# Kernel tuning notes

Hardware: AMD Instinct MI355X
Metric: run time of the kernel (lower is better)

## Reference

```python
"""Hybrid decoder trunk: DEPTH layers of a Hymba-style parallel-head-group block.

Each layer is macaron-style:
  x += 0.5 * g0 * SwiGLU(adaRMSNorm0(x))
  x += g1 * W_out[ concat( DilatedAttn(h1), ShortGatedConv(h1) ) ],  h1 = adaRMSNorm1(x)
  x += 0.5 * g2 * SwiGLU(adaRMSNorm2(x))
where adaRMSNorm_i(x) = RMSNorm(x) * (1 + scale_i(c)) + shift_i(c) and (shift, scale, gate)
come from a per-layer linear map of silu(c).
One combined input projection feeds both mixers: q|k|v for the attention head group and
B|C|u for the short-conv channel group.
Dilated attention (LongNet mixture of dilations, causal, NoPE, QK-norm): every attention
head evaluates three branches (window, dilation) in {(128,1),(512,4),(2048,16)}; query t
attends to t, t-d, t-2d, ... down to t-window (keys gathered by stride via a residue-class
reshape, then a banded 128-block sliding window). Branch outputs are combined with weights
proportional to their softmax denominators.
Short conv: y = B * conv3(C * u), causal depthwise width-3 convolution over positions.

Inputs:  x (BATCH, SEQ, D_MODEL), c (BATCH, D_MODEL), stacked per-layer weights.
Output:  (BATCH, SEQ, D_MODEL).
"""
import jax, jax.numpy as jnp
from jax import lax

D_MODEL = 1024
BATCH = 4
SEQ = 8192
DEPTH = 2

ATTN_WIDTH = D_MODEL // 2
HEAD_DIM = 64
N_ATTN_HEADS = ATTN_WIDTH // HEAD_DIM
CONV_WIDTH = D_MODEL - ATTN_WIDTH
CONV_K = 3
DILATED_BRANCHES = ((128, 1), (512, 4), (2048, 16))
BLOCK = 128
D_FF = 2816
N_SUB = 3
N_MOD = 3
IN_COLS = 3 * ATTN_WIDTH + 3 * CONV_WIDTH
EPS = 1e-6
NEG = -1e30


def _rmsnorm(x, g):
    xf = x.astype(jnp.float32)
    y = xf * lax.rsqrt(jnp.mean(xf * xf, axis=-1, keepdims=True) + EPS)
    return (y * g.astype(jnp.float32)).astype(x.dtype)


def _band_attention(q, k, v, span):
    """Causal sliding window over a (strided) sequence: query i sees keys i-span..i.
    q, k, v: (N, L, H, hd), L a multiple of BLOCK, span <= BLOCK.
    Returns normalised output (N, L, H, hd) and log softmax denominator (N, L, H) in f32."""
    n, L, h, hd = q.shape
    nb = L // BLOCK
    qb = q.reshape(n, nb, BLOCK, h, hd)
    kb = k.reshape(n, nb, BLOCK, h, hd)
    vb = v.reshape(n, nb, BLOCK, h, hd)
    zk = jnp.zeros_like(kb[:, :1])
    k2 = jnp.concatenate([jnp.concatenate([zk, kb[:, :-1]], axis=1), kb], axis=2)
    v2 = jnp.concatenate([jnp.concatenate([zk, vb[:, :-1]], axis=1), vb], axis=2)
    s = jnp.einsum('nbqhd,nbkhd->nbhqk', qb, k2).astype(jnp.float32) * (hd ** -0.5)
    qi = jnp.arange(BLOCK)[:, None] + BLOCK
    kj = jnp.arange(2 * BLOCK)[None, :]
    dist = qi - kj
    band = (dist >= 0) & (dist <= span)
    blk = jnp.arange(nb)[:, None, None]
    mask = band[None] & ((blk > 0) | (kj[None] >= BLOCK))
    s = jnp.where(mask[None, :, None], s, NEG)
    m = jnp.max(s, axis=-1, keepdims=True)
    p = jnp.exp(s - m)
    l = jnp.sum(p, axis=-1, keepdims=True)
    o = jnp.einsum('nbhqk,nbkhd->nbqhd', (p / l).astype(v.dtype), v2)
    lse = (m + jnp.log(l))[..., 0]
    return o.reshape(n, L, h, hd), lse.transpose(0, 1, 3, 2).reshape(n, L, h)


def _dilated_branch(q, k, v, window, dilation):
    """Query t attends to t - j*dilation, j = 0..window/dilation. Keys gathered by stride:
    positions t = m*dilation + r are regrouped by residue r, giving a dense sliding window
    on each strided subsequence."""
    b, s, h, hd = q.shape
    L = s // dilation
    Lp = -(-L // BLOCK) * BLOCK

    def to_res(t):
        t = t.reshape(b, L, dilation, h, hd).transpose(0, 2, 1, 3, 4).reshape(b * dilation, L, h, hd)
        return jnp.pad(t, ((0, 0), (0, Lp - L), (0, 0), (0, 0)))

    o, lse = _band_attention(to_res(q), to_res(k), to_res(v), window // dilation)
    o = o[:, :L].reshape(b, dilation, L, h, hd).transpose(0, 2, 1, 3, 4).reshape(b, s, h, hd)
    lse = lse[:, :L].reshape(b, dilation, L, h).transpose(0, 2, 1, 3).reshape(b, s, h)
    return o, lse


def _dilated_attention(q, k, v):
    outs, lses = [], []
    for window, dilation in DILATED_BRANCHES:
        o, lse = _dilated_branch(q, k, v, window, dilation)
        outs.append(o)
        lses.append(lse)
    wts = jax.nn.softmax(jnp.stack(lses, axis=-1), axis=-1)
    return jnp.einsum('bshr,rbshd->bshd', wts.astype(q.dtype), jnp.stack(outs, axis=0))


def _short_conv(u, w, bias):
    """Causal depthwise conv, width CONV_K: y[t] = sum_k w[k] u[t-CONV_K+1+k]."""
    y = lax.conv_general_dilated(
        u, w[:, None, :].astype(u.dtype), window_strides=(1,),
        padding=((CONV_K - 1, 0),), dimension_numbers=('NWC', 'WIO', 'NWC'),
        feature_group_count=u.shape[-1])
    return y + bias


def _swiglu(h, w1, w2):
    g, up = jnp.split(h @ w1, 2, axis=-1)
    return (jax.nn.silu(g) * up) @ w2


def _mixer(h, w_in, q_g, k_g, conv_w, conv_b, w_out):
    b, s, _ = h.shape
    A, C = ATTN_WIDTH, CONV_WIDTH
    proj = h @ w_in
    q, k, v, gb, gc, u = jnp.split(proj, [A, 2 * A, 3 * A, 3 * A + C, 3 * A + 2 * C], axis=-1)
    q = _rmsnorm(q.reshape(b, s, N_ATTN_HEADS, HEAD_DIM), q_g)
    k = _rmsnorm(k.reshape(b, s, N_ATTN_HEADS, HEAD_DIM), k_g)
    v = v.reshape(b, s, N_ATTN_HEADS, HEAD_DIM)
    y_attn = _dilated_attention(q, k, v).reshape(b, s, A)
    y_conv = gb * _short_conv(gc * u, conv_w, conv_b)
    return jnp.concatenate([y_attn, y_conv], axis=-1) @ w_out


def setup_inputs(seed: int = 0) -> dict:
    key = jax.random.key(seed)
    ks = jax.random.split(key, 14)
    D = D_MODEL
    nrm = jax.random.normal
    return {
        "x": nrm(ks[0], (BATCH, SEQ, D), jnp.float32),
        "c": nrm(ks[1], (BATCH, D), jnp.float32),
        "w_ada": nrm(ks[2], (DEPTH, D, N_SUB * N_MOD * D), jnp.float32) * (0.5 * D ** -0.5),
        "b_ada": nrm(ks[3], (DEPTH, N_SUB * N_MOD * D), jnp.float32) * 0.02,
        "norm_g": 1.0 + 0.02 * nrm(ks[4], (DEPTH, N_SUB, D), jnp.float32),
        "w_in": nrm(ks[5], (DEPTH, D, IN_COLS), jnp.float32) * D ** -0.5,
        "q_norm_g": 1.0 + 0.02 * nrm(ks[6], (DEPTH, HEAD_DIM), jnp.float32),
        "k_norm_g": 1.0 + 0.02 * nrm(ks[7], (DEPTH, HEAD_DIM), jnp.float32),
        "conv_w": nrm(ks[8], (DEPTH, CONV_K, CONV_WIDTH), jnp.float32) * CONV_K ** -0.5,
        "conv_b": nrm(ks[9], (DEPTH, CONV_WIDTH), jnp.float32) * 0.02,
        "w_out": nrm(ks[10], (DEPTH, D, D), jnp.float32) * D ** -0.5,
        "ffn_w1": nrm(ks[11], (DEPTH, 2, D, 2 * D_FF), jnp.float32) * D ** -0.5,
        "ffn_w2": nrm(ks[12], (DEPTH, 2, D_FF, D), jnp.float32) * D_FF ** -0.5,
    }


def reference(x, c, w_ada, b_ada, norm_g, w_in, q_norm_g, k_norm_g, conv_w, conv_b,
              w_out, ffn_w1, ffn_w2):
    b = x.shape[0]
    for layer in range(DEPTH):
        mod = (jax.nn.silu(c) @ w_ada[layer] + b_ada[layer]).reshape(b, N_SUB, N_MOD, D_MODEL)
        shift = mod[:, :, 0, None, :]
        scale = mod[:, :, 1, None, :]
        gate = mod[:, :, 2, None, :]

        def ada(z, i):
            return _rmsnorm(z, norm_g[layer, i]) * (1.0 + scale[:, i]) + shift[:, i]

        x = x + 0.5 * gate[:, 0] * _swiglu(ada(x, 0), ffn_w1[layer, 0], ffn_w2[layer, 0])
        x = x + gate[:, 1] * _mixer(ada(x, 1), w_in[layer], q_norm_g[layer], k_norm_g[layer],
                                    conv_w[layer], conv_b[layer], w_out[layer])
        x = x + 0.5 * gate[:, 2] * _swiglu(ada(x, 2), ffn_w1[layer, 1], ffn_w2[layer, 1])
    return x
```

## Files before the change

### kernel.hip

```cpp
#include <hip/hip_runtime.h>
#include <hip/hip_cooperative_groups.h>
#include <cstdio>
#include <cstdint>
namespace cg = cooperative_groups;
namespace pg8 {
#define PG8_LAS __attribute__((address_space(3)))
typedef unsigned short bf16_t;
typedef short bf16x8 __attribute__((ext_vector_type(8)));
typedef float f32x4 __attribute__((ext_vector_type(4)));
typedef unsigned u32x4 __attribute__((ext_vector_type(4)));
constexpr int BM = 256, BK = 64, HALF = 128, HTB = HALF * BK * 2  , STAGE_BYTES = 8 * HTB, NXCD = 8, WGM = 8;

__host__ __device__ __forceinline__ int lds_byte(int r, int c) { const int st = (r >> 4) * 2 + (c >> 5), rr = r & 15, cc = c & 31, ob = rr * 64 + cc * 2; return st * 1024 + (ob ^ (((ob >> 9) & 1) << 5)); }
__host__ __device__ __forceinline__ void stage_rc(int b, int& R, int& C) { const int st = b / 1024, sb = b % 1024, swz = sb ^ (((sb >> 9) & 1) << 5); R = (st >> 1) * 16 + swz / 64; C = (st & 1) * 32 + (swz % 64) / 2; }
__host__ __device__ __forceinline__ int perm32(int rho) { const int n = rho >> 4, i = rho & 15; return 8 * (i >> 2) + 4 * n + (i & 3); }

struct Unit { int pm, pn; };
struct Gemm { const bf16_t* A; const bf16_t* Bt; int M, N, K; };

struct StaticOrder {
    int nM, nN, nwg, G, c;
    __host__ __device__ void init(int M, int N, int G_, int c_) { nM = M / BM; nN = N / BM; nwg = nM * nN; G = G_; c = c_; }
    __host__ __device__ bool next(int i, Unit& u) const {
        const long L = (long)i * G + c; if (L >= nwg) return false;
        int wgid = (int)L; { const int q = nwg / NXCD, r = nwg % NXCD, xcd = wgid % NXCD, off = wgid / NXCD; wgid = (xcd < r ? xcd * (q + 1) : r * (q + 1) + (xcd - r) * q) + off; }
        const int nig = WGM * nN, gid = wgid / nig, fm = gid * WGM, gsz = (nM - fm) < WGM ? (nM - fm) : WGM;
        u.pm = fm + ((wgid % nig) % gsz); u.pn = (wgid % nig) / gsz; return true;
    }
    __device__ __forceinline__ void a_ready(const Unit&) const {}
    __device__ __forceinline__ void done(const Unit&) const {}
};

typedef unsigned u32x2 __attribute__((ext_vector_type(2)));
__device__ __forceinline__ unsigned cvt_pk_bf16(float lo, float hi) { typedef float f2 __attribute__((ext_vector_type(2))); typedef __bf16 b2 __attribute__((ext_vector_type(2)));
    f2 v = {lo, hi}; b2 b = __builtin_convertvector(v, b2); return __builtin_bit_cast(unsigned, b); }
__device__ __forceinline__ float silu_f(float g) { return g * __builtin_amdgcn_rcpf(1.0f + __builtin_amdgcn_exp2f(-1.4426950408889634f * g)); }

struct EpiSwiglu {
    static constexpr bool PERM = true, AFTER_DRAIN = false;
    bf16_t* O; int ldc;
    const float* rss; const float* sw;
    __device__ __forceinline__ void operator()(const f32x4 (&acc)[2][2][4][2], const Unit& u, int wr, int wc, int fr, int fq) const {
        const int row0 = u.pm * BM + wr * 64 + fr, col0 = u.pn * HALF + wc * 32 + 8 * fq;
        const float* swp = sw + (size_t)((u.pm * BM) >> 13) * (2 * 2816) + u.pn * BM + wc * 32 + 8 * fq;
        f32x4 sv[2][2];
#pragma unroll
        for (int bj = 0; bj < 2; ++bj)
#pragma unroll
            for (int n = 0; n < 2; ++n) sv[bj][n] = *(const f32x4*)(swp + bj * HALF + 4 * n);
#pragma unroll
        for (int ai = 0; ai < 2; ++ai)
#pragma unroll
            for (int m = 0; m < 4; ++m) {
                const float rs = __builtin_amdgcn_rsqf(rss[row0 + ai * HALF + m * 16] * (1.0f / 1024.0f) + 1e-6f);
                const f32x4 g0 = acc[ai][0][m][0] * rs + sv[0][0], g1 = acc[ai][0][m][1] * rs + sv[0][1], u0 = acc[ai][1][m][0] * rs + sv[1][0], u1 = acc[ai][1][m][1] * rs + sv[1][1];
                u32x4 w;
                w.x = cvt_pk_bf16(silu_f(g0[0]) * u0[0], silu_f(g0[1]) * u0[1]); w.y = cvt_pk_bf16(silu_f(g0[2]) * u0[2], silu_f(g0[3]) * u0[3]);
                w.z = cvt_pk_bf16(silu_f(g1[0]) * u1[0], silu_f(g1[1]) * u1[1]); w.w = cvt_pk_bf16(silu_f(g1[2]) * u1[2], silu_f(g1[3]) * u1[3]);
                *(u32x4*)(O + (size_t)(row0 + ai * HALF + m * 16) * ldc + col0) = w;
            }
    }
};
struct EpiWin {
    static constexpr bool PERM = true, AFTER_DRAIN = false;
    bf16_t* O; int ldc; bf16_t* QKV; const float* qg; const float* kg; float qscale; const float* rss; const float* sw;
    __device__ __forceinline__ void operator()(const f32x4 (&acc)[2][2][4][2], const Unit& u, int wr, int wc, int fr, int fq) const {
        const int row0 = u.pm * BM + wr * 64 + fr, col0 = u.pn * BM + wc * 64 + 8 * fq;
        const int kind = u.pn < 2 ? 1 : (u.pn < 4 ? 2 : 0);
        f32x4 gv[2][2];
#pragma unroll
        for (int bj = 0; bj < 2; ++bj)
#pragma unroll
            for (int n = 0; n < 2; ++n) gv[bj][n] = kind ? *(const f32x4*)((kind == 1 ? qg : kg) + 32 * bj + 8 * fq + 4 * n) : (f32x4){1.f, 1.f, 1.f, 1.f};
        const float ks = kind == 1 ? qscale : 1.0f;
        const float* swp = sw + (size_t)((u.pm * BM) >> 13) * (2 * 2816) + u.pn * BM + wc * 32 + 8 * fq;
        f32x4 sv[2][2];
#pragma unroll
        for (int bj = 0; bj < 2; ++bj)
#pragma unroll
            for (int n = 0; n < 2; ++n) sv[bj][n] = *(const f32x4*)(swp + bj * HALF + 4 * n);
#pragma unroll
        for (int ai = 0; ai < 2; ++ai)
#pragma unroll
            for (int m = 0; m < 4; ++m) {
                const float rn = __builtin_amdgcn_rsqf(rss[row0 + ai * HALF + m * 16] * (1.0f / 1024.0f) + 1e-6f);
                f32x4 hv[2][2];
#pragma unroll
                for (int bj = 0; bj < 2; ++bj)
#pragma unroll
                    for (int n = 0; n < 2; ++n) hv[bj][n] = acc[ai][bj][m][n] * rn + sv[bj][n];
                float rs = 1.0f;
                if (kind) {
                    float ss = 0.f;
#pragma unroll
                    for (int bj = 0; bj < 2; ++bj)
#pragma unroll
                        for (int n = 0; n < 2; ++n) { const f32x4 x = hv[bj][n]; ss += (x[0] * x[0] + x[1] * x[1]) + (x[2] * x[2] + x[3] * x[3]); }
                    ss += __shfl_xor(ss, 16); ss += __shfl_xor(ss, 32);
                    rs = ks * __builtin_amdgcn_rsqf(ss * (1.0f / 64.0f) + 1e-6f);
                }
                const int row = row0 + ai * HALF + m * 16;
                bf16_t* rowp = u.pn < 6 ? QKV + ((size_t)(((u.pn >> 1) * 4 + (row >> 13)) * 8 + (u.pn & 1) * 4 + wc) * 8192 + (row & 8191)) * 64 + 8 * fq
                                        : O + (size_t)row * ldc + (col0 - 1536);
#pragma unroll
                for (int bj = 0; bj < 2; ++bj) {
                    const f32x4 v0 = hv[bj][0] * (gv[bj][0] * rs), v1 = hv[bj][1] * (gv[bj][1] * rs);
                    u32x4 w; w.x = cvt_pk_bf16(v0[0], v0[1]); w.y = cvt_pk_bf16(v0[2], v0[3]); w.z = cvt_pk_bf16(v1[0], v1[1]); w.w = cvt_pk_bf16(v1[2], v1[3]);
                    *(u32x4*)(rowp + 32 * bj) = w;
                }
            }
    }
};
struct EpiResid {
    static constexpr bool PERM = false, AFTER_DRAIN = false;
    struct P { const float* xin; float* out; const float* gate; bf16_t* xg; float* rss; const float* ng; const float* nmod; float gs; int has; };
    const PG8_LAS P* pp;
    __device__ __forceinline__ void operator()(const f32x4 (&acc)[2][2][4][2], const Unit& u, int wr, int wc, int fr, int fq) const {
        const float* xin = pp->xin; float* out = pp->out; const float* gate = pp->gate; bf16_t* xg = pp->xg; float* rss = pp->rss; const float* ng = pp->ng; const float* nmod = pp->nmod;
        const float gs = pp->gs; const int has = pp->has;
        const int b = (u.pm * BM) >> 13;
        const float* gp = gate + (size_t)b * 9216;
        const int row0 = u.pm * BM + wr * 64 + fr, col0 = u.pn * BM + wc * 32 + 4 * fq;
        f32x4 gv[2][2], Gn[2][2];
#pragma unroll
        for (int bj = 0; bj < 2; ++bj)
#pragma unroll
            for (int n = 0; n < 2; ++n) { gv[bj][n] = *(const f32x4*)(gp + col0 + bj * HALF + n * 16) * gs;
                Gn[bj][n] = *(const f32x4*)(ng + col0 + bj * HALF + n * 16) * (*(const f32x4*)(nmod + (size_t)b * 9216 + 1024 + col0 + bj * HALF + n * 16) + 1.0f); }
#pragma unroll
        for (int ai = 0; ai < 2; ++ai)
#pragma unroll
            for (int m = 0; m < 4; ++m) { const int row = row0 + ai * HALF + m * 16; const size_t off = (size_t)row * 1024 + col0; float ss = 0.f;
#pragma unroll
                for (int bj = 0; bj < 2; ++bj)
#pragma unroll
                    for (int n = 0; n < 2; ++n) { const f32x4 xv = *(const f32x4*)(xin + off + bj * HALF + n * 16); const f32x4 o = xv + gv[bj][n] * acc[ai][bj][m][n];
                        *(f32x4*)(out + off + bj * HALF + n * 16) = o;
                        if (has) { const f32x4 y = o * Gn[bj][n]; u32x2 w; w.x = cvt_pk_bf16(y[0], y[1]); w.y = cvt_pk_bf16(y[2], y[3]); *(u32x2*)(xg + off + bj * HALF + n * 16) = w;
                            ss += (o[0] * o[0] + o[1] * o[1]) + (o[2] * o[2] + o[3] * o[3]); } }
                if (has) { ss += __shfl_xor(ss, 16); ss += __shfl_xor(ss, 32);
                    if (fq == 0) __hip_atomic_fetch_add(rss + row, ss, __ATOMIC_RELAXED, __HIP_MEMORY_SCOPE_AGENT); } }
    }
};
template <class Epi, class Sched, bool ALIGN_EPI = false, bool SP2 = false>
__device__ __forceinline__ void gemm_phase(PG8_LAS unsigned char* lds, const int tid, const Gemm g, const Sched& S, const Epi& E) {
    const int wid = __builtin_amdgcn_readfirstlane(tid >> 6), lane = tid & 63, wr = wid >> 2, wc = wid & 3, fr = lane & 15, fq = lane >> 4;
    const int K = g.K, nt = K / BK;
    unsigned voffA[2], voffB[2];
#pragma unroll
    for (int i = 0; i < 2; ++i) { int R, C; stage_rc(tid * 16 + i * 8192, R, C); const int Rb = Epi::PERM ? ((R & ~31) + perm32(R & 31)) : R;
        voffA[i] = (unsigned)(R * K + C) * 2u; voffB[i] = (unsigned)(Rb * K + C) * 2u; }
    const size_t kstep = (size_t)(BK * 2);
    const size_t hstep = (size_t)HALF * K * 2;
    const size_t tstep = 2 * hstep;
    const unsigned ldsw = (unsigned)wid * 1024u;
    const int aoff = lds_byte(wr * 64 + fr, fq * 8), boff = lds_byte(wc * 32 + fr, fq * 8);
#define PG8_SA(b, h) (((b) * 2 + (h)) * HTB)
#define PG8_SB(b, h) ((4 + (b) * 2 + (h)) * HTB)
#define PG8_STAGE(bufoff, gbase, voff) do { _Pragma("unroll") for (int _i = 0; _i < 2; ++_i) \
        __builtin_amdgcn_global_load_lds((const unsigned*)((const char*)(gbase) + (voff)[_i]), (PG8_LAS unsigned*)(lds + (bufoff) + ldsw + _i * 8192), 16, 0, 0); } while (0)
#define PG8_LDA(dst, b, h) do { _Pragma("unroll") for (int m = 0; m < 4; ++m) _Pragma("unroll") for (int k = 0; k < 2; ++k) dst[m][k] = *(const PG8_LAS bf16x8*)(lds + PG8_SA(b, h) + aoff + m * 2048 + k * 1024); } while (0)
#define PG8_LDB(dst, b, h) do { _Pragma("unroll") for (int n = 0; n < 2; ++n) _Pragma("unroll") for (int k = 0; k < 2; ++k) dst[n][k] = *(const PG8_LAS bf16x8*)(lds + PG8_SB(b, h) + boff + n * 2048 + k * 1024); } while (0)
#define PG8_MMA(ai, bj, At, Bt) do { __builtin_amdgcn_s_setprio(1); _Pragma("unroll") for (int m = 0; m < 4; ++m) _Pragma("unroll") for (int n = 0; n < 2; ++n) _Pragma("unroll") for (int k = 0; k < 2; ++k) \
        acc[ai][bj][m][n] = __builtin_amdgcn_mfma_f32_16x16x32_bf16(Bt[n][k], At[m][k], acc[ai][bj][m][n], 0, 0, 0); __builtin_amdgcn_s_setprio(0); } while (0)
#define PG8_WAIT_V(n) asm volatile("s_waitcnt vmcnt(" #n ")" ::: "memory")
#define PG8_WAIT_L(n) asm volatile("s_waitcnt lgkmcnt(" #n ")" ::: "memory")
#define PG8_BAR __builtin_amdgcn_s_barrier()
#define PG8_SCHED __builtin_amdgcn_sched_barrier(0)
    Unit cur, nxt; int ui = 0;
    if (!S.next(0, cur)) return;
    f32x4 acc[2][2][4][2];
#pragma unroll
    for (int a = 0; a < 2; ++a)
#pragma unroll
        for (int b = 0; b < 2; ++b)
#pragma unroll
            for (int m = 0; m < 4; ++m)
#pragma unroll
                for (int n = 0; n < 2; ++n) acc[a][b][m][n] = (f32x4){0.f, 0.f, 0.f, 0.f};
    bf16x8 At[4][2], B0[2][2], B1[2][2];
    const char* cA = (const char*)g.A + (size_t)cur.pm * tstep; const char* cB = (const char*)g.Bt + (size_t)cur.pn * tstep;
    S.a_ready(cur);
    if constexpr (SP2) {
        PG8_STAGE(PG8_SB(0, 0), cB, voffB); PG8_STAGE(PG8_SB(0, 1), cB + hstep, voffB); PG8_STAGE(PG8_SA(0, 0), cA, voffA); PG8_STAGE(PG8_SA(0, 1), cA + hstep, voffA);
        if (wr == 1) PG8_BAR;
        PG8_WAIT_V(2); PG8_BAR;
        PG8_STAGE(PG8_SB(1, 0), cB + kstep, voffB); PG8_STAGE(PG8_SA(1, 0), cA + kstep, voffA); PG8_STAGE(PG8_SB(1, 1), cB + hstep + kstep, voffB);
        PG8_WAIT_V(6); PG8_BAR;
    } else {
        PG8_STAGE(PG8_SB(0, 0), cB, voffB); PG8_STAGE(PG8_SA(0, 0), cA, voffA); PG8_STAGE(PG8_SB(0, 1), cB + hstep, voffB); PG8_STAGE(PG8_SA(0, 1), cA + hstep, voffA);
        if (wr == 1) PG8_BAR;
        PG8_WAIT_V(4); PG8_BAR;
        PG8_STAGE(PG8_SB(1, 0), cB + kstep, voffB); PG8_STAGE(PG8_SA(1, 0), cA + kstep, voffA); PG8_STAGE(PG8_SB(1, 1), cB + hstep + kstep, voffB);
        PG8_WAIT_V(6); PG8_BAR;
    }
    for (;;) {
        const bool has_next = S.next(ui + 1, nxt);
        const char* nA = has_next ? (const char*)g.A + (size_t)nxt.pm * tstep : cA; const char* nB = has_next ? (const char*)g.Bt + (size_t)nxt.pn * tstep : cB;
        for (int t = 0; t < nt; t += 2) {
            const bool last = (t == nt - 2);
            const char* a1 = cA + (size_t)(t + 1) * kstep;
            const char* a2 = last ? nA : cA + (size_t)(t + 2) * kstep; const char* b2 = last ? nB : cB + (size_t)(t + 2) * kstep;
            const char* a3 = a2 + kstep; const char* b3 = b2 + kstep;
            if (last && has_next) S.a_ready(nxt);
            if constexpr (SP2) {
            PG8_LDB(B0, 0, 0); PG8_LDB(B1, 0, 1); PG8_SCHED; PG8_LDA(At, 0, 0); PG8_STAGE(PG8_SA(1, 1), a1 + hstep, voffA);
            PG8_WAIT_V(8); PG8_WAIT_L(0); PG8_BAR; PG8_MMA(0, 0, At, B0); PG8_MMA(0, 1, At, B1); PG8_BAR; PG8_SCHED;
            PG8_LDA(At, 0, 1); PG8_STAGE(PG8_SB(0, 0), b2, voffB); PG8_STAGE(PG8_SB(0, 1), b2 + hstep, voffB); PG8_STAGE(PG8_SA(0, 0), a2, voffA);
            PG8_WAIT_V(8); PG8_WAIT_L(0); PG8_BAR; PG8_MMA(1, 0, At, B0); PG8_MMA(1, 1, At, B1); PG8_BAR; PG8_SCHED;
            PG8_LDB(B0, 1, 0); PG8_LDB(B1, 1, 1); PG8_SCHED; PG8_LDA(At, 1, 0); PG8_STAGE(PG8_SA(0, 1), a2 + hstep, voffA);
            PG8_WAIT_V(8); PG8_WAIT_L(0); PG8_BAR; PG8_MMA(0, 0, At, B0); PG8_MMA(0, 1, At, B1); PG8_BAR; PG8_SCHED;
            PG8_LDA(At, 1, 1); PG8_STAGE(PG8_SB(1, 0), b3, voffB); PG8_STAGE(PG8_SB(1, 1), b3 + hstep, voffB); PG8_STAGE(PG8_SA(1, 0), a3, voffA);
            PG8_WAIT_V(8); PG8_WAIT_L(0); PG8_BAR; PG8_MMA(1, 0, At, B0); PG8_MMA(1, 1, At, B1); PG8_BAR; PG8_SCHED;
            } else {
            PG8_LDB(B0, 0, 0); PG8_SCHED; PG8_LDA(At, 0, 0); PG8_STAGE(PG8_SA(1, 1), a1 + hstep, voffA);
            PG8_WAIT_L(8); PG8_BAR; PG8_WAIT_L(0); PG8_MMA(0, 0, At, B0); PG8_BAR; PG8_SCHED;
            PG8_LDB(B1, 0, 1); PG8_STAGE(PG8_SB(0, 0), b2, voffB);
            PG8_BAR; PG8_WAIT_L(0); PG8_MMA(0, 1, At, B1); PG8_BAR;
            PG8_LDA(At, 0, 1); PG8_STAGE(PG8_SA(0, 0), a2, voffA);
            PG8_BAR; PG8_WAIT_L(0); PG8_MMA(1, 0, At, B0); PG8_BAR; PG8_SCHED;
            PG8_STAGE(PG8_SB(0, 1), b2 + hstep, voffB);
            PG8_WAIT_V(6); PG8_BAR; PG8_MMA(1, 1, At, B1); PG8_BAR;
            PG8_LDB(B0, 1, 0); PG8_SCHED; PG8_LDA(At, 1, 0); PG8_STAGE(PG8_SA(0, 1), a2 + hstep, voffA);
            PG8_WAIT_L(8); PG8_BAR; PG8_WAIT_L(0); PG8_MMA(0, 0, At, B0); PG8_BAR; PG8_SCHED;
            PG8_LDB(B1, 1, 1); PG8_STAGE(PG8_SB(1, 0), b3, voffB);
            PG8_BAR; PG8_WAIT_L(0); PG8_MMA(0, 1, At, B1); PG8_BAR;
            PG8_LDA(At, 1, 1); PG8_STAGE(PG8_SA(1, 0), a3, voffA);
            PG8_BAR; PG8_WAIT_L(0); PG8_MMA(1, 0, At, B0); PG8_BAR; PG8_SCHED;
            PG8_STAGE(PG8_SB(1, 1), b3 + hstep, voffB);
            PG8_WAIT_V(6); PG8_BAR; PG8_MMA(1, 1, At, B1); PG8_BAR;
            }
        }
        if constexpr (ALIGN_EPI) { if (wr == 0) PG8_BAR; }
        if constexpr (!Epi::AFTER_DRAIN) { E(acc, cur, wr, wc, fr, fq); S.done(cur); }
        if (!has_next) break;
#pragma unroll
        for (int a = 0; a < 2; ++a)
#pragma unroll
            for (int b = 0; b < 2; ++b)
#pragma unroll
                for (int m = 0; m < 4; ++m)
#pragma unroll
                    for (int n = 0; n < 2; ++n) acc[a][b][m][n] = (f32x4){0.f, 0.f, 0.f, 0.f};
        cur = nxt; cA = nA; cB = nB; ++ui;
        if constexpr (ALIGN_EPI) { if (wr == 1) PG8_BAR; }
    }
    PG8_WAIT_V(0);
    if constexpr (!ALIGN_EPI) { if (wr == 0) PG8_BAR; }
    PG8_BAR;
    if constexpr (Epi::AFTER_DRAIN) { E.fused(acc, cur, wr, wc, fr, fq, lds, wid, lane); S.done(cur); }
#undef PG8_SA
#undef PG8_SB
#undef PG8_STAGE
#undef PG8_LDA
#undef PG8_LDB
#undef PG8_MMA
#undef PG8_WAIT_V
#undef PG8_WAIT_L
#undef PG8_BAR
#undef PG8_SCHED
}
}

#define LAS __attribute__((address_space(3)))
typedef unsigned short bf16_t;
typedef short bf16x8 __attribute__((ext_vector_type(8)));
typedef short s16x4 __attribute__((ext_vector_type(4)));
typedef float f32x4 __attribute__((ext_vector_type(4)));
typedef float f32x16 __attribute__((ext_vector_type(16)));
typedef unsigned u32x4 __attribute__((ext_vector_type(4)));
typedef unsigned u32x2 __attribute__((ext_vector_type(2)));
constexpr int DM = 1024, NB = 4, SEQ = 8192, DEPTH = 2, FF = 2816, NH = 8, HD = 64, AW = 512, INC = 3072, MODW = 9216;
constexpr int M = NB * SEQ;
constexpr float EPS = 1e-6f;
constexpr float QSCALE = 0.125f * 1.4426950408889634f;
constexpr float NEGBIG = -1e30f;
constexpr int NWAVES = 8, NTHR = 512;
constexpr size_t MiB = 1u << 20;
constexpr size_t WS_MOD = 0;
constexpr size_t WS_W = 2 * MiB;
constexpr size_t W1_BYTES = (size_t)2 * FF * DM * 2, W2_BYTES = (size_t)DM * FF * 2, WIN_BYTES = (size_t)INC * DM * 2, WOUT_BYTES = (size_t)DM * DM * 2;
constexpr size_t LW_W1 = 0, LW_W2 = 2 * W1_BYTES, LW_WIN = LW_W2 + 2 * W2_BYTES, LW_WOUT = LW_WIN + WIN_BYTES, LW_BYTES = LW_WOUT + WOUT_BYTES;
static_assert(WS_W + DEPTH * LW_BYTES <= 88 * MiB, "weights");
constexpr size_t WS_H = 88 * MiB;
constexpr size_t WS_YC = 152 * MiB;
constexpr size_t WS_ACT = 216 * MiB;
constexpr size_t WS_QKV = WS_ACT + 96 * MiB;
constexpr size_t WS_O23 = 408 * MiB;
constexpr size_t WS_LSE = 472 * MiB;
constexpr size_t WS_CTL = 474 * MiB, CTL_BYTES = 16384;
constexpr int NSW = 2 * FF;
constexpr size_t WS_SW = WS_CTL + CTL_BYTES, SW_BYTES = (size_t)DEPTH * 3 * NB * NSW * 4;
constexpr size_t WS_RSS = WS_SW + SW_BYTES, RSS_BYTES = (size_t)DEPTH * 3 * M * 4;
constexpr size_t ZERO_BYTES = CTL_BYTES + SW_BYTES + RSS_BYTES;
constexpr size_t WS_ST = 476 * MiB;
static_assert(WS_CTL + ZERO_BYTES <= WS_ST, "zeroed region");
constexpr size_t WS_END = 477 * MiB;
constexpr int RING_BYTES = 131072, WSCR_OFF = RING_BYTES, MISC_OFF = RING_BYTES + NWAVES * 512, LDS_BYTES = MISC_OFF + 256;

__device__ __forceinline__ float bf_lo(unsigned u) { return __uint_as_float(u << 16); }
__device__ __forceinline__ float bf_hi(unsigned u) { return __uint_as_float(u & 0xffff0000u); }
__device__ __forceinline__ float wave_sum(float v) {
#pragma unroll
    for (int o = 1; o < 64; o <<= 1) v += __shfl_xor(v, o);
    return v;
}
using pg8::cvt_pk_bf16;

struct In { const float *x, *c, *w_ada, *b_ada, *norm_g, *w_in, *q_g, *k_g, *conv_w, *conv_b, *w_out, *w1, *w2; };

__device__ __forceinline__ void mod_phase(const In& I, unsigned char* ws, LAS unsigned char* lds, int tid, int lane, int wave) {
    LAS float* sc = (LAS float*)(lds + 69632);
    LAS float* red = (LAS float*)(lds + 69632 + 16384);
    float* mod = (float*)(ws + WS_MOD); float* ST = (float*)(ws + WS_ST);
    for (int i = tid; i < NB * DM; i += NTHR) { const float v = I.c[i]; sc[i] = v / (1.0f + __expf(-v)); }
    __syncthreads();
    for (int it = blockIdx.x; it < DEPTH * (MODW / 64); it += gridDim.x) {
        const int l = it / (MODW / 64), j0 = (it % (MODW / 64)) * 64;
        const float* wp = I.w_ada + (size_t)l * DM * MODW + j0 + lane;
        float a0 = 0.f, a1 = 0.f, a2 = 0.f, a3 = 0.f; const int k0 = wave * 128;
#pragma unroll 8
        for (int k = k0; k < k0 + 128; ++k) { const float w = wp[(size_t)k * MODW]; a0 += sc[k] * w; a1 += sc[DM + k] * w; a2 += sc[2 * DM + k] * w; a3 += sc[3 * DM + k] * w; }
        red[(wave * 4 + 0) * 64 + lane] = a0; red[(wave * 4 + 1) * 64 + lane] = a1; red[(wave * 4 + 2) * 64 + lane] = a2; red[(wave * 4 + 3) * 64 + lane] = a3;
        __syncthreads();
        if (tid < 256) { const int b = tid >> 6, cl = tid & 63; float s = 0.f;
#pragma unroll
            for (int w = 0; w < 8; ++w) s += red[(w * 4 + b) * 64 + cl];
            const int j = j0 + cl; const float v = s + I.b_ada[(size_t)l * MODW + j];
            mod[(size_t)(l * NB + b) * MODW + j] = v;
            const int sub = j / 3072, jj = j % 3072; if (jj < DM) ST[((size_t)(l * 3 + sub) * DM + jj) * NB + b] = v; }
        __syncthreads();
    }
}
__device__ __forceinline__ void transpose_item(const float* W, int K, int N, bf16_t* WT, int k0, int src_n0, int dst_n0, LAS float* scr, int lane, const float* st, float* sw) {
#pragma unroll 8
    for (int i = 0; i < 32; ++i) { const int kk = 2 * i + (lane >> 5); scr[kk * 33 + (lane & 31)] = W[(size_t)(k0 + kk) * N + src_n0 + (lane & 31)]; }
    asm volatile("s_waitcnt lgkmcnt(0)" ::: "memory");
    const int c = lane & 7;
#pragma unroll
    for (int j = 0; j < 4; ++j) { const int n = (lane >> 3) + 8 * j; const LAS float* s = scr + (8 * c) * 33 + n;
        u32x4 o; o.x = cvt_pk_bf16(s[0 * 33], s[1 * 33]); o.y = cvt_pk_bf16(s[2 * 33], s[3 * 33]); o.z = cvt_pk_bf16(s[4 * 33], s[5 * 33]); o.w = cvt_pk_bf16(s[6 * 33], s[7 * 33]);
        *(u32x4*)(WT + (size_t)(dst_n0 + n) * K + k0 + 8 * c) = o; }
    if (st) { const int n = lane & 31, hf = lane >> 5; f32x4 a4 = {0.f, 0.f, 0.f, 0.f};
#pragma unroll 8
        for (int i = 0; i < 32; ++i) { const int kk = hf * 32 + i; a4 += *(const f32x4*)(st + (size_t)(k0 + kk) * NB) * scr[kk * 33 + n]; }
#pragma unroll
        for (int b = 0; b < 4; ++b) a4[b] += __shfl_xor(a4[b], 32);
        if (hf == 0) {
#pragma unroll
            for (int b = 0; b < 4; ++b) __hip_atomic_fetch_add(sw + (size_t)b * NSW + dst_n0 + n, a4[b], __ATOMIC_RELAXED, __HIP_MEMORY_SCOPE_AGENT); } }
    asm volatile("s_waitcnt lgkmcnt(0)" ::: "memory");
}
__device__ __forceinline__ void weights_phase(const In& I, unsigned char* ws, LAS unsigned char* lds, int tid, int lane, int wave) {
    LAS float* scr = (LAS float*)(lds + wave * 8448);
    const int gw = blockIdx.x * NWAVES + wave, NGW = gridDim.x * NWAVES;
    const float* ST = (const float*)(ws + WS_ST); float* SW = (float*)(ws + WS_SW);
    constexpr int I_W1 = (DM / 64) * (2 * FF / 32), I_W2 = (FF / 64) * (DM / 32), I_WIN = (DM / 64) * (INC / 32), I_WOUT = (DM / 64) * (DM / 32);
    constexpr int I_LAYER = 2 * I_W1 + 2 * I_W2 + I_WIN + I_WOUT;
    for (int it = gw; it < DEPTH * I_LAYER; it += NGW) {
        const int l = it / I_LAYER; int r = it % I_LAYER;
        unsigned char* lw = ws + WS_W + (size_t)l * LW_BYTES;
        if (r < 2 * I_W1) { const int f = r / I_W1; r %= I_W1; const int nblk = 2 * FF / 32, kb = r / nblk, nb = r % nblk, n0 = nb * 32;
            const int pn = n0 >> 8, bj = (n0 >> 7) & 1, i = n0 & 127, sub = 2 * f;
            transpose_item(I.w1 + (size_t)(l * 2 + f) * DM * 2 * FF, DM, 2 * FF, (bf16_t*)(lw + LW_W1 + f * W1_BYTES), kb * 64, bj * FF + 128 * pn + i, n0, scr, lane,
                           ST + (size_t)(l * 3 + sub) * DM * NB, SW + (size_t)(l * 3 + sub) * NB * NSW); continue; }
        r -= 2 * I_W1;
        if (r < 2 * I_W2) { const int f = r / I_W2; r %= I_W2; const int nblk = DM / 32, kb = r / nblk, nb = r % nblk;
            transpose_item(I.w2 + (size_t)(l * 2 + f) * FF * DM, FF, DM, (bf16_t*)(lw + LW_W2 + f * W2_BYTES), kb * 64, nb * 32, nb * 32, scr, lane, nullptr, nullptr); continue; }
        r -= 2 * I_W2;
        if (r < I_WIN) { const int nblk = INC / 32, kb = r / nblk, nb = r % nblk, n0 = nb * 32; const int pn = n0 >> 8, bj = (n0 >> 7) & 1, wc = (n0 >> 5) & 3;
            transpose_item(I.w_in + (size_t)l * DM * INC, DM, INC, (bf16_t*)(lw + LW_WIN), kb * 64, 256 * pn + 64 * wc + 32 * bj, n0, scr, lane,
                           ST + (size_t)(l * 3 + 1) * DM * NB, SW + (size_t)(l * 3 + 1) * NB * NSW); continue; }
        r -= I_WIN;
        { const int nblk = DM / 32, kb = r / nblk, nb = r % nblk;
            transpose_item(I.w_out + (size_t)l * DM * DM, DM, DM, (bf16_t*)(lw + LW_WOUT), kb * 64, nb * 32, nb * 32, scr, lane, nullptr, nullptr); }
    }
    const float* mod = (const float*)(ws + WS_MOD); bf16_t* XG = (bf16_t*)(ws + WS_H); float* RSS = (float*)(ws + WS_RSS);
    for (int chunk = gw; chunk < M / 16; chunk += NGW) {
        const int row0 = chunk * 16, b = row0 >> 13;
        const float* mp = mod + (size_t)b * MODW;
        f32x4 G[4];
#pragma unroll
        for (int j = 0; j < 4; ++j) { const int c = 4 * lane + 256 * j; G[j] = *(const f32x4*)(I.norm_g + c) * (*(const f32x4*)(mp + DM + c) + 1.0f); }
        for (int r = 0; r < 16; ++r) {
            const f32x4* xr = (const f32x4*)(I.x + (size_t)(row0 + r) * DM) + lane;
            f32x4 v[4]; float ssq = 0.f;
#pragma unroll
            for (int j = 0; j < 4; ++j) { v[j] = xr[64 * j]; ssq += (v[j].x * v[j].x + v[j].y * v[j].y) + (v[j].z * v[j].z + v[j].w * v[j].w); }
            ssq = wave_sum(ssq);
            if (lane == 0) RSS[row0 + r] = ssq;
            u32x2* o8 = (u32x2*)(XG + (size_t)(row0 + r) * DM) + lane;
#pragma unroll
            for (int j = 0; j < 4; ++j) { const f32x4 o = v[j] * G[j]; u32x2 w; w.x = cvt_pk_bf16(o.x, o.y); w.y = cvt_pk_bf16(o.z, o.w); o8[64 * j] = w; }
        }
    }
}

__device__ __forceinline__ int crow(int i, int hi) { return (i & 3) + 8 * (i >> 2) + 4 * hi; }
typedef short v4i16_t __attribute__((ext_vector_type(4)));
__device__ __forceinline__ s16x4 vtr(LAS const unsigned char* p) { return __builtin_bit_cast(s16x4, __builtin_amdgcn_ds_read_tr16_b64_v4i16((LAS v4i16_t*)p)); }

struct AttnItem { int dil, b, h, r, nb, br; };
template <bool FINAL> __device__ __forceinline__ AttnItem attn_decode(int R, int wid) {
    AttnItem t; const int it = 2 * R + (wid >> 2);
    if (!FINAL) { const int br = it >> 11, rem = it & 2047, bh = rem >> 6, rn = rem & 63; t.br = br; t.dil = br ? 16 : 4; const int nbc = 64 / t.dil; t.r = rn / nbc; t.nb = rn % nbc; t.b = bh >> 3; t.h = bh & 7; }
    else { const int bh = it >> 6; t.br = 0; t.dil = 1; t.r = 0; t.nb = it & 63; t.b = bh >> 3; t.h = bh & 7; }
    return t;
}
__device__ __forceinline__ void attn_load(const bf16_t* proj, const AttnItem& t, u32x4 (&kv)[8], u32x4 (&vv)[8], int tid) {
    const int th = tid & 255;
    const bf16_t* kb = proj + (size_t)((NB + t.b) * NH + t.h) * SEQ * HD;
#pragma unroll
    for (int c = 0; c < 8; ++c) { const int idx = th + 256 * c, j = idx >> 3, ch = idx & 7; const int sidx = (t.nb - 1) * 128 + j;
        if (sidx >= 0) { const bf16_t* p = kb + ((size_t)sidx * t.dil + t.r) * HD + ch * 8; kv[c] = *(const u32x4*)p; vv[c] = *(const u32x4*)(p + (size_t)NB * NH * SEQ * HD); }
        else { kv[c] = (u32x4){0u, 0u, 0u, 0u}; vv[c] = (u32x4){0u, 0u, 0u, 0u}; } }
}
__device__ __forceinline__ void attn_load_q(const bf16_t* proj, const AttnItem& t, bf16x8 (&qf)[4], int lane, int wid) {
    const int w = wid & 3, r32 = lane & 31, hi = lane >> 5;
    const size_t qrow = (size_t)(t.b * NH + t.h) * SEQ + (size_t)(t.nb * 128 + 32 * w + r32) * t.dil + t.r;
#pragma unroll
    for (int ks = 0; ks < 4; ++ks) qf[ks] = *(const bf16x8*)(proj + qrow * HD + 16 * ks + 8 * hi);
}
__device__ __forceinline__ void attn_stage(LAS unsigned char* lds, const u32x4 (&kv)[8], const u32x4 (&vv)[8], int tid, int wid) {
    const int th = tid & 255; LAS unsigned char* Kl = lds + (wid >> 2) * 65536; LAS unsigned char* Vl = Kl + 32768;
#pragma unroll
    for (int c = 0; c < 8; ++c) { const int idx = th + 256 * c, j = idx >> 3, ch = idx & 7;
        *(LAS u32x4*)(Kl + j * 128 + ((ch ^ ((j >> 1) & 7)) * 16)) = kv[c];
        *(LAS u32x4*)(Vl + j * 128 + (((ch >> 2) ^ ((j >> 1) & 1)) * 64) + (ch & 3) * 16) = vv[c]; }
}
template <bool FINAL>
__device__ __forceinline__ void attn_compute(LAS unsigned char* lds, const bf16_t* proj, const AttnItem& t, const AttnItem& nxt, bool more, bf16x8 (&qf)[4], bf16_t* o23, float* lse23, bf16_t* ycat, int lane, int wid) {
    const int w = wid & 3, r32 = lane & 31, hi = lane >> 5;
    LAS unsigned char* Kl = lds + (wid >> 2) * 65536; LAS unsigned char* Vl = Kl + 32768;
    const int nb = t.nb;
    f32x16 o[2];
#pragma unroll
    for (int d = 0; d < 2; ++d) o[d] = (f32x16){0.f, 0.f, 0.f, 0.f, 0.f, 0.f, 0.f, 0.f, 0.f, 0.f, 0.f, 0.f, 0.f, 0.f, 0.f, 0.f};
    const int i16 = lane & 15, q4 = i16 >> 2, p4 = i16 & 3, blk = (lane >> 4) & 1;
    float mx = NEGBIG, l = 0.f;
#pragma unroll
    for (int tt = 4; tt >= 0; --tt) {
        if (nb == 0 && w + tt < 4) continue;
        const int kvrow = 32 * (w + tt) + r32;
        f32x16 sc = {0.f, 0.f, 0.f, 0.f, 0.f, 0.f, 0.f, 0.f, 0.f, 0.f, 0.f, 0.f, 0.f, 0.f, 0.f, 0.f};
#pragma unroll
        for (int ks = 0; ks < 4; ++ks) { const bf16x8 kf = *(LAS const bf16x8*)(Kl + kvrow * 128 + (((2 * ks + hi) ^ ((kvrow >> 1) & 7)) * 16)); sc = __builtin_amdgcn_mfma_f32_32x32x16_bf16(kf, qf[ks], sc, 0, 0, 0); }
        if (tt == 4) {
#pragma unroll
            for (int i = 0; i < 16; ++i) if (crow(i, hi) > r32) sc[i] = NEGBIG; }
        if (tt == 0) {
#pragma unroll
            for (int i = 0; i < 16; ++i) if (crow(i, hi) < r32) sc[i] = NEGBIG; }
        float tm = sc[0];
#pragma unroll
        for (int i = 1; i < 16; ++i) tm = fmaxf(tm, sc[i]);
        tm = fmaxf(tm, __shfl_xor(tm, 32));
        const float mn = fmaxf(mx, tm);
        if (tt != 4) { const float f = __builtin_amdgcn_exp2f(mx - mn); l *= f;
#pragma unroll
            for (int d = 0; d < 2; ++d)
#pragma unroll
                for (int i = 0; i < 16; ++i) o[d][i] *= f; }
        mx = mn;
#pragma unroll
        for (int i = 0; i < 16; ++i) { const float p = __builtin_amdgcn_exp2f(sc[i] - mx); sc[i] = p; l += p; }
#pragma unroll
        for (int s2 = 0; s2 < 2; ++s2) {
            u32x4 pw; pw.x = cvt_pk_bf16(sc[8 * s2 + 0], sc[8 * s2 + 1]); pw.y = cvt_pk_bf16(sc[8 * s2 + 2], sc[8 * s2 + 3]);
            pw.z = cvt_pk_bf16(sc[8 * s2 + 4], sc[8 * s2 + 5]); pw.w = cvt_pk_bf16(sc[8 * s2 + 6], sc[8 * s2 + 7]);
            const bf16x8 pf = __builtin_bit_cast(bf16x8, pw);
            const int kvr = 32 * (w + tt) + 16 * s2 + 4 * hi + q4;
#pragma unroll
            for (int d = 0; d < 2; ++d) {
                LAS const unsigned char* vp = Vl + kvr * 128 + ((d ^ ((q4 >> 1) & 1)) * 64) + 32 * blk + 8 * p4;
                const s16x4 lo = vtr(vp), hi4 = vtr(vp + 8 * 128);
                const bf16x8 vf = (bf16x8){lo[0], lo[1], lo[2], lo[3], hi4[0], hi4[1], hi4[2], hi4[3]};
                o[d] = __builtin_amdgcn_mfma_f32_32x32x16_bf16(vf, pf, o[d], 0, 0, 0);
            }
        }
    }
    l += __shfl_xor(l, 32);
    if (more) attn_load_q(proj, nxt, qf, lane, wid);
    const float lse = mx + __builtin_amdgcn_logf(l);
    const int tok = (nb * 128 + 32 * w + r32) * t.dil + t.r;
    const size_t qrow = (size_t)t.b * SEQ + tok, hrow = (size_t)(t.b * NH + t.h) * SEQ + tok;
    if (!FINAL) {
        const float c1 = 1.0f / l;
        if (hi == 0) lse23[(size_t)t.br * M * NH + hrow] = lse;
        bf16_t* ob = o23 + ((size_t)t.br * M * NH + hrow) * HD + 4 * hi;
#pragma unroll
        for (int d = 0; d < 2; ++d)
#pragma unroll
            for (int g = 0; g < 4; ++g) { u32x2 wv; wv.x = cvt_pk_bf16(o[d][4 * g] * c1, o[d][4 * g + 1] * c1); wv.y = cvt_pk_bf16(o[d][4 * g + 2] * c1, o[d][4 * g + 3] * c1); *(u32x2*)(ob + 32 * d + 8 * g) = wv; }
    } else {
        const float l2 = lse23[hrow], l3 = lse23[(size_t)M * NH + hrow];
        const float mm = fmaxf(lse, fmaxf(l2, l3));
        const float e1 = __builtin_amdgcn_exp2f(lse - mm), e2 = __builtin_amdgcn_exp2f(l2 - mm), e3 = __builtin_amdgcn_exp2f(l3 - mm);
        const float inv = 1.0f / (e1 + e2 + e3);
        const float c1 = e1 * inv / l, c2 = e2 * inv, c3 = e3 * inv;
        const bf16_t* o2 = o23 + hrow * HD + 4 * hi; const bf16_t* o3 = o2 + (size_t)M * AW;
        bf16_t* yo = ycat + qrow * DM + t.h * HD + 4 * hi;
#pragma unroll
        for (int d = 0; d < 2; ++d)
#pragma unroll
            for (int g = 0; g < 4; ++g) { const u32x2 a2 = *(const u32x2*)(o2 + 32 * d + 8 * g), a3 = *(const u32x2*)(o3 + 32 * d + 8 * g);
                u32x2 wv;
                wv.x = cvt_pk_bf16(c1 * o[d][4 * g] + c2 * bf_lo(a2.x) + c3 * bf_lo(a3.x), c1 * o[d][4 * g + 1] + c2 * bf_hi(a2.x) + c3 * bf_hi(a3.x));
                wv.y = cvt_pk_bf16(c1 * o[d][4 * g + 2] + c2 * bf_lo(a2.y) + c3 * bf_lo(a3.y), c1 * o[d][4 * g + 3] + c2 * bf_hi(a2.y) + c3 * bf_hi(a3.y));
                *(u32x2*)(yo + 32 * d + 8 * g) = wv; }
    }
}
template <bool FINAL>
__device__ __forceinline__ void attn_phase(LAS unsigned char* lds, const bf16_t* proj, bf16_t* o23, float* lse23, bf16_t* ycat, int tid, int lane, int wid) {
    constexpr int NR = FINAL ? 1024 : 2048;
    int R = blockIdx.x; if (R >= NR) return;
    u32x4 kv[8], vv[8]; bf16x8 qf[4];
    AttnItem cur = attn_decode<FINAL>(R, wid);
    attn_load(proj, cur, kv, vv, tid); attn_load_q(proj, cur, qf, lane, wid);
    for (;;) {
        attn_stage(lds, kv, vv, tid, wid);
        __syncthreads();
        const int Rn = R + gridDim.x; const bool more = Rn < NR;
        AttnItem nxt = cur;
        if (more) { nxt = attn_decode<FINAL>(Rn, wid); attn_load(proj, nxt, kv, vv, tid); }
        attn_compute<FINAL>(lds, proj, cur, nxt, more, qf, o23, lse23, ycat, lane, wid);
        __syncthreads();
        if (!more) break;
        cur = nxt; R = Rn;
    }
}
__device__ __forceinline__ void conv_phase(const bf16_t* proj, bf16_t* ycat, const float* cw, const float* cb, int tid) {
    const int c0 = (tid & 63) * 8;
    float w0[8], w1[8], w2[8], bb[8];
#pragma unroll
    for (int e = 0; e < 8; ++e) { w0[e] = cw[c0 + e]; w1[e] = cw[AW + c0 + e]; w2[e] = cw[2 * AW + c0 + e]; bb[e] = cb[c0 + e]; }
    for (int chunk = (blockIdx.x * NTHR + tid) >> 6; chunk < M / 16; chunk += (gridDim.x * NTHR) >> 6) {
        const int row0 = chunk * 16, t0 = row0 & (SEQ - 1);
        float p1[8], p2[8];
#pragma unroll
        for (int e = 0; e < 8; ++e) { p1[e] = 0.f; p2[e] = 0.f; }
        if (t0 >= 2) {
            const bf16_t* p = proj + (size_t)(row0 - 2) * 1536 + c0;
            const u32x4 ga = *(const u32x4*)(p + 512), ua = *(const u32x4*)(p + 1024), gb1 = *(const u32x4*)(p + 1536 + 512), ub1 = *(const u32x4*)(p + 1536 + 1024);
#pragma unroll
            for (int e = 0; e < 4; ++e) { p2[2 * e] = bf_lo(ga[e]) * bf_lo(ua[e]); p2[2 * e + 1] = bf_hi(ga[e]) * bf_hi(ua[e]); p1[2 * e] = bf_lo(gb1[e]) * bf_lo(ub1[e]); p1[2 * e + 1] = bf_hi(gb1[e]) * bf_hi(ub1[e]); }
        }
#pragma unroll 4
        for (int rr = 0; rr < 16; ++rr) {
            const bf16_t* p = proj + (size_t)(row0 + rr) * 1536 + c0;
            const u32x4 gb = *(const u32x4*)p, gc = *(const u32x4*)(p + 512), uu = *(const u32x4*)(p + 1024);
            float p0[8], y[8];
#pragma unroll
            for (int e = 0; e < 4; ++e) { p0[2 * e] = bf_lo(gc[e]) * bf_lo(uu[e]); p0[2 * e + 1] = bf_hi(gc[e]) * bf_hi(uu[e]); }
#pragma unroll
            for (int e = 0; e < 8; ++e) y[e] = w2[e] * p0[e] + w1[e] * p1[e] + w0[e] * p2[e] + bb[e];
            u32x4 o;
#pragma unroll
            for (int e = 0; e < 4; ++e) o[e] = cvt_pk_bf16(bf_lo(gb[e]) * y[2 * e], bf_hi(gb[e]) * y[2 * e + 1]);
            *(u32x4*)(ycat + (size_t)(row0 + rr) * DM + AW + c0) = o;
#pragma unroll
            for (int e = 0; e < 8; ++e) { p2[e] = p1[e]; p1[e] = p0[e]; }
        }
    }
}


#define XB_TMO      128
#define XB_XCNT(j)  (256  + 64 * (j))
#define XB_XSUB(j)  (1280 + 64 * (j))
#define XB_XGEN(j)  (2304 + 64 * (j))
#define XB_TOP      3328
#define XB_TOPGEN   3392
#define XCD_BAR_WORDS 3456
#define XB_SPIN_CAP (1u << 18)

__device__ __forceinline__ unsigned xb_ld(unsigned* p)              { return __hip_atomic_load(p, __ATOMIC_RELAXED, __HIP_MEMORY_SCOPE_AGENT); }
__device__ __forceinline__ unsigned xb_add(unsigned* p, unsigned v) { return __hip_atomic_fetch_add(p, v, __ATOMIC_RELAXED, __HIP_MEMORY_SCOPE_AGENT); }
__device__ __forceinline__ unsigned xb_xcc_id() { return (unsigned)__builtin_amdgcn_s_getreg((3 << 11) | 20) & 0xFu; }
#define XB_SPIN(cond, bar) do { unsigned _sp = 0; while (cond) { __builtin_amdgcn_s_sleep(1); \
    if ((++_sp & 255u) == 0u) { if (xb_ld(&(bar)[XB_TMO])) break; if (_sp > XB_SPIN_CAP) { atomicAdd(&(bar)[XB_TMO], 1u); break; } } } } while (0)

struct XcdBarrier {
    unsigned* bar; unsigned x;
    volatile LAS unsigned* st;
};

__device__ __forceinline__ XcdBarrier xcd_barrier_post(unsigned* bar, volatile LAS unsigned* st) {
    XcdBarrier b; b.bar = bar; b.x = xb_xcc_id(); b.st = st;
    if (threadIdx.x == 0) (void)xb_add(&bar[XB_XCNT(b.x)], 1u);
    return b;
}
__device__ __forceinline__ void xcd_barrier_complete(unsigned* bar, unsigned x, unsigned& nloc, unsigned& nx) {
    const unsigned G = gridDim.x * gridDim.y * gridDim.z;
    unsigned sum, cnt, mine, sp = 0u;
    for (;;) {
        sum = 0u; cnt = 0u; mine = 0u;
#pragma unroll
        for (unsigned j = 0; j < 16; ++j) { const unsigned c = xb_ld(&bar[XB_XCNT(j)]); sum += c; cnt += (c > 0u) ? 1u : 0u; mine = (j == x) ? c : mine; }
        if (sum == G) break;
        __builtin_amdgcn_s_sleep(1);
        if ((++sp & 255u) == 0u) { if (xb_ld(&bar[XB_TMO])) break; if (sp > XB_SPIN_CAP) { atomicAdd(&bar[XB_TMO], 1u); break; } }
    }
    nloc = mine > 0u ? mine : 1u; nx = cnt > 0u ? cnt : 1u;
}

__device__ __forceinline__ void xcd_barrier(const XcdBarrier& b) {
    asm volatile("s_waitcnt vmcnt(0)" ::: "memory");
    __syncthreads();
    if (threadIdx.x == 0) {
        unsigned* bar = b.bar;
        __builtin_amdgcn_s_waitcnt(0);
        unsigned nloc = b.st[0], nx = b.st[1];
        if (nloc == 0u) { xcd_barrier_complete(bar, b.x, nloc, nx); b.st[0] = nloc; b.st[1] = nx; }
        const unsigned old = xb_add(&bar[XB_XSUB(b.x)], 1u);
        const unsigned gen = old / nloc;
        if (old + 1u == (gen + 1u) * nloc) {
            __builtin_amdgcn_fence(__ATOMIC_RELEASE, "agent");
            asm volatile("s_waitcnt vmcnt(0)" ::: "memory");
            const unsigned og = xb_add(&bar[XB_TOP], 1u);
            const unsigned tg = og / nx;
            if (og + 1u == (tg + 1u) * nx) xb_add(&bar[XB_TOPGEN], 1u);
            else XB_SPIN(xb_ld(&bar[XB_TOPGEN]) == tg, bar);
            __builtin_amdgcn_fence(__ATOMIC_ACQUIRE, "agent");
            xb_add(&bar[XB_XGEN(b.x)], 1u);
            asm volatile("s_waitcnt vmcnt(0)" ::: "memory");
        } else {
            XB_SPIN(xb_ld(&bar[XB_XGEN(b.x)]) == gen, bar);
            __builtin_amdgcn_fence(__ATOMIC_ACQUIRE, "agent");
            asm volatile("s_waitcnt vmcnt(0)" ::: "memory");
        }
    }
    __syncthreads();
}

#ifndef MK_MULTI
#define MK_MULTI 0
#endif
constexpr int N_PHASES = 2 + 8 * DEPTH;
#ifndef PROBE_DUP_MASK
#define PROBE_DUP_MASK 0
#endif
struct Args { In in; float* out; unsigned char* ws; int ph_lo, ph_hi; };
static_assert(sizeof(Args) == 15 * 8 + 8, "Args has no padding");
template <class T> __device__ __forceinline__ T* uptr(T* p) {
    const unsigned long long v = (unsigned long long)p;
    const unsigned lo = __builtin_amdgcn_readfirstlane((unsigned)v), hi = __builtin_amdgcn_readfirstlane((unsigned)(v >> 32));
    return (T*)(((unsigned long long)hi << 32) | lo);
}

__global__ void __launch_bounds__(NTHR, 2) fwd_megakernel(Args a) {
    extern __shared__ __attribute__((aligned(16))) unsigned char lds_raw[];
    LAS unsigned char* lds = (LAS unsigned char*)lds_raw;
    cg::grid_group grid = cg::this_grid();
    const int wave0 = __builtin_amdgcn_readfirstlane(threadIdx.x >> 6);
    unsigned char* ws = a.ws;
    volatile LAS unsigned* MISC = (volatile LAS unsigned*)(lds + MISC_OFF);
    if (threadIdx.x < 16) MISC[threadIdx.x] = 0u;
    __syncthreads();
    XcdBarrier bar; bar.bar = (unsigned*)(ws + WS_CTL); bar.x = 0; bar.st = nullptr;
    if (a.ph_hi - a.ph_lo > 1) bar = xcd_barrier_post((unsigned*)(ws + WS_CTL), MISC + 8);
    float* mod = (float*)(ws + WS_MOD);
    bf16_t* XG = (bf16_t*)(ws + WS_H); bf16_t* YC = (bf16_t*)(ws + WS_YC); bf16_t* ACT = (bf16_t*)(ws + WS_ACT);
    bf16_t* QKVb = (bf16_t*)(ws + WS_QKV);
    bf16_t* O23 = (bf16_t*)(ws + WS_O23); float* LSE = (float*)(ws + WS_LSE);
    float* SW = (float*)(ws + WS_SW); float* RSS = (float*)(ws + WS_RSS);
    for (int ph_ = a.ph_lo; ph_ < a.ph_hi; ++ph_) {
        int ph = ph_; asm volatile("" : "+s"(ph));
        int nrep = ph < 2 ? 1 : ((PROBE_DUP_MASK >> ((ph - 2) % 8)) & 1) + 1; asm volatile("" : "+s"(nrep));
        for (int rep = 0; rep < nrep; ++rep) {
        asm volatile("" : "+s"(ph));
        int wave = wave0; asm volatile("" : "+s"(wave));
        int lane = (int)__builtin_amdgcn_mbcnt_hi(~0u, __builtin_amdgcn_mbcnt_lo(~0u, 0u)); asm volatile("" : "+v"(lane));
        const int tid = wave * 64 + lane;
        if (ph == 0) { mod_phase(a.in, ws, lds, tid, lane, wave); }
        else if (ph == 1) { weights_phase(a.in, ws, lds, tid, lane, wave); }
        else {
            const int q = ph - 2, L = q / 8, k = q % 8;
            unsigned char* lw = ws + WS_W + (size_t)L * LW_BYTES;
            const float* lmod = mod + (size_t)L * NB * MODW;
            if (k == 0 || k == 6) {
                const int f = k == 6, sub = 2 * f;
                pg8::Gemm g{XG, (const bf16_t*)(lw + LW_W1 + f * W1_BYTES), M, 2 * FF, DM}; pg8::StaticOrder S; S.init(M, 2 * FF, gridDim.x, blockIdx.x);
                pg8::EpiSwiglu E{ACT, FF, RSS + (size_t)(L * 3 + sub) * M, SW + (size_t)(L * 3 + sub) * NB * NSW};
                pg8::gemm_phase<pg8::EpiSwiglu, pg8::StaticOrder, true, true>(lds, tid, g, S, E);
            } else if (k == 1 || k == 7 || k == 5) {
                const int f = k == 7, sub = k == 1 ? 0 : (k == 5 ? 1 : 2);
                const float* xcur = (L == 0 && k == 1) ? a.in.x : a.out;
                const bf16_t* A = k == 5 ? YC : ACT; const bf16_t* Bt = k == 5 ? (const bf16_t*)(lw + LW_WOUT) : (const bf16_t*)(lw + LW_W2 + f * W2_BYTES);
                pg8::Gemm g{A, Bt, M, DM, k == 5 ? DM : FF}; pg8::StaticOrder S; S.init(M, DM, gridDim.x, blockIdx.x);
                const int nn = L * 3 + sub + 1;
                const bool has = nn < DEPTH * 3; const int ni = has ? nn : 0;
                LAS pg8::EpiResid::P* pp = (LAS pg8::EpiResid::P*)(lds + MISC_OFF + 64);
                if (tid == 0) { pp->xin = xcur; pp->out = a.out; pp->gate = lmod + sub * 3 * DM + 2 * DM; pp->xg = XG; pp->rss = RSS + (size_t)ni * M; pp->ng = a.in.norm_g + (size_t)ni * DM;
                    pp->nmod = mod + (size_t)(ni / 3) * NB * MODW + (ni % 3) * 3 * DM; pp->gs = k == 5 ? 1.0f : 0.5f; pp->has = has ? 1 : 0; }
                __syncthreads();
                pg8::EpiResid E{pp};
                pg8::gemm_phase<pg8::EpiResid, pg8::StaticOrder, true, true>(lds, tid, g, S, E);
            } else if (k == 2) {
                pg8::Gemm g{XG, (const bf16_t*)(lw + LW_WIN), M, INC, DM}; pg8::StaticOrder S; S.init(M, INC, gridDim.x, blockIdx.x);
                pg8::EpiWin E{ACT, 1536, QKVb, a.in.q_g + L * HD, a.in.k_g + L * HD, QSCALE, RSS + (size_t)(L * 3 + 1) * M, SW + (size_t)(L * 3 + 1) * NB * NSW};
                pg8::gemm_phase<pg8::EpiWin, pg8::StaticOrder, true, true>(lds, tid, g, S, E);
            } else if (k == 3) {
                attn_phase<false>(lds, QKVb, O23, LSE, nullptr, tid, lane, wave);
            } else {
                attn_phase<true>(lds, QKVb, O23, LSE, YC, tid, lane, wave);
                conv_phase(ACT, YC, a.in.conv_w + (size_t)L * 3 * AW, a.in.conv_b + (size_t)L * AW, tid);
            }
        }
        __syncthreads(); }
        if (ph_ + 1 < a.ph_hi) { if (ph_ == 0) grid.sync(); else xcd_barrier(bar); }
    }
}

extern "C" void kernel_launch(void* const* d_in, const int* in_sizes, int n_in, void* d_out, int out_size, void* d_ws, size_t ws_size, hipStream_t stream) {
    static int grid_blocks = 0;
    if (grid_blocks == 0) {
        if (n_in != 13 || in_sizes[0] != M * DM || out_size != M * DM || ws_size < WS_END) { fprintf(stderr, "kernel_launch: unexpected shapes (n_in %d, in0 %d, out %d, ws %zu)\n", n_in, n_in > 0 ? in_sizes[0] : -1, out_size, ws_size); grid_blocks = -1; return; }
        int dev = 0, cus = 0, per_cu = 0;
        hipGetDevice(&dev);
        hipDeviceGetAttribute(&cus, hipDeviceAttributeMultiprocessorCount, dev);
        if (hipFuncSetAttribute((const void*)fwd_megakernel, hipFuncAttributeMaxDynamicSharedMemorySize, LDS_BYTES) != hipSuccess) fprintf(stderr, "kernel_launch: hipFuncSetAttribute failed\n");
        if (hipOccupancyMaxActiveBlocksPerMultiprocessor(&per_cu, (const void*)fwd_megakernel, NTHR, LDS_BYTES) != hipSuccess || per_cu < 1) { fprintf(stderr, "kernel_launch: occupancy query says %d\n", per_cu); per_cu = 1; }
        (void)hipGetLastError();
        grid_blocks = cus * per_cu;
    }
    if (grid_blocks < 0) return;
    Args a{};
    const float** ip = (const float**)&a.in;
    for (int i = 0; i < 13; ++i) ip[i] = (const float*)d_in[i];
    a.out = (float*)d_out; a.ws = (unsigned char*)d_ws;
    if (hipMemsetAsync((char*)d_ws + WS_CTL, 0, ZERO_BYTES, stream) != hipSuccess) { fprintf(stderr, "kernel_launch: memset failed\n"); return; }
#if MK_MULTI
    for (int ph = 0; ph < N_PHASES; ++ph) { a.ph_lo = ph; a.ph_hi = ph + 1; hipLaunchKernelGGL(fwd_megakernel, dim3(grid_blocks), dim3(NTHR), LDS_BYTES, stream, a); }
#else
    a.ph_lo = 0; a.ph_hi = N_PHASES;
    void* args[] = {&a};
    hipError_t e = hipLaunchCooperativeKernel((const void*)fwd_megakernel, dim3(grid_blocks), dim3(NTHR), args, LDS_BYTES, stream);
    if (e != hipSuccess) fprintf(stderr, "cooperative launch failed: %s (grid %d)\n", hipGetErrorString(e), grid_blocks);
#endif
}
```

Before: 3.335 ms.

## Fold norm modulation into per-batch weights, bf16 residual stream, permuted QKV layout

Folds the adaRMSNorm gain and (1+scale) into per-batch copies of W1/W_in during weight preparation, so the residual epilogue no longer computes the normalized activation. The running residual is kept in bf16 and fp32 is written only at the final layer. It also permutes the K/V layout for the dilated gathers, fuses C*u into the input-projection epilogue, and reworks the attention scheduling and mod projection. Together these cut epilogue memory traffic and conv reads, at the cost of larger weight storage and bf16 rounding of the residual stream.

New measurement: 2.993 ms. 10.3% less time.

```diff
diff --git a/kernel.hip b/kernel.hip
--- a/kernel.hip
+++ b/kernel.hip
@@ -16,7 +16,7 @@
 __host__ __device__ __forceinline__ int perm32(int rho) { const int n = rho >> 4, i = rho & 15; return 8 * (i >> 2) + 4 * n + (i & 3); }
 
 struct Unit { int pm, pn; };
-struct Gemm { const bf16_t* A; const bf16_t* Bt; int M, N, K; };
+struct Gemm { const bf16_t* A; const bf16_t* Bt; int M, N, K; size_t bstride; };
 
 struct StaticOrder {
     int nM, nN, nwg, G, c;
@@ -48,11 +48,16 @@
         for (int bj = 0; bj < 2; ++bj)
 #pragma unroll
             for (int n = 0; n < 2; ++n) sv[bj][n] = *(const f32x4*)(swp + bj * HALF + 4 * n);
+        float rsv[2][4];
 #pragma unroll
         for (int ai = 0; ai < 2; ++ai)
 #pragma unroll
+            for (int m = 0; m < 4; ++m) rsv[ai][m] = rss[row0 + ai * HALF + m * 16];
+#pragma unroll
+        for (int ai = 0; ai < 2; ++ai)
+#pragma unroll
             for (int m = 0; m < 4; ++m) {
-                const float rs = __builtin_amdgcn_rsqf(rss[row0 + ai * HALF + m * 16] * (1.0f / 1024.0f) + 1e-6f);
+                const float rs = __builtin_amdgcn_rsqf(rsv[ai][m] * (1.0f / 1024.0f) + 1e-6f);
                 const f32x4 g0 = acc[ai][0][m][0] * rs + sv[0][0], g1 = acc[ai][0][m][1] * rs + sv[0][1], u0 = acc[ai][1][m][0] * rs + sv[1][0], u1 = acc[ai][1][m][1] * rs + sv[1][1];
                 u32x4 w;
                 w.x = cvt_pk_bf16(silu_f(g0[0]) * u0[0], silu_f(g0[1]) * u0[1]); w.y = cvt_pk_bf16(silu_f(g0[2]) * u0[2], silu_f(g0[3]) * u0[3]);
@@ -79,11 +84,16 @@
         for (int bj = 0; bj < 2; ++bj)
 #pragma unroll
             for (int n = 0; n < 2; ++n) sv[bj][n] = *(const f32x4*)(swp + bj * HALF + 4 * n);
+        float rsv[2][4];
 #pragma unroll
         for (int ai = 0; ai < 2; ++ai)
 #pragma unroll
+            for (int m = 0; m < 4; ++m) rsv[ai][m] = rss[row0 + ai * HALF + m * 16];
+#pragma unroll
+        for (int ai = 0; ai < 2; ++ai)
+#pragma unroll
             for (int m = 0; m < 4; ++m) {
-                const float rn = __builtin_amdgcn_rsqf(rss[row0 + ai * HALF + m * 16] * (1.0f / 1024.0f) + 1e-6f);
+                const float rn = __builtin_amdgcn_rsqf(rsv[ai][m] * (1.0f / 1024.0f) + 1e-6f);
                 f32x4 hv[2][2];
 #pragma unroll
                 for (int bj = 0; bj < 2; ++bj)
@@ -100,7 +110,15 @@
                     rs = ks * __builtin_amdgcn_rsqf(ss * (1.0f / 64.0f) + 1e-6f);
                 }
                 const int row = row0 + ai * HALF + m * 16;
-                bf16_t* rowp = u.pn < 6 ? QKV + ((size_t)(((u.pn >> 1) * 4 + (row >> 13)) * 8 + (u.pn & 1) * 4 + wc) * 8192 + (row & 8191)) * 64 + 8 * fq
+                const int tk = row & 8191, tp = (tk & ~2047) | ((tk & 15) << 7) | ((tk & 2047) >> 4);
+                if (u.pn >= 8) {
+                    const f32x4 p0 = hv[0][0] * hv[1][0], p1 = hv[0][1] * hv[1][1];
+                    u32x4 w; w.x = cvt_pk_bf16(p0[0], p0[1]); w.y = cvt_pk_bf16(p0[2], p0[3]); w.z = cvt_pk_bf16(p1[0], p1[1]); w.w = cvt_pk_bf16(p1[2], p1[3]);
+                    *(u32x4*)(O + (size_t)row * ldc + 512 + 128 * (u.pn - 8) + 32 * wc + 8 * fq) = w;
+                    continue;
+                }
+                const size_t hrow = (size_t)((row >> 13) * 8 + (u.pn & 1) * 4 + wc) * 8192 + tp;
+                bf16_t* rowp = u.pn < 2 ? QKV + hrow * 64 + 8 * fq : u.pn < 6 ? QKV + (size_t)4 * 8 * 8192 * 64 + hrow * 128 + ((u.pn >> 1) - 1) * 64 + 8 * fq
                                         : O + (size_t)row * ldc + (col0 - 1536);
 #pragma unroll
                 for (int bj = 0; bj < 2; ++bj) {
@@ -112,34 +130,42 @@
     }
 };
 struct EpiResid {
-    static constexpr bool PERM = false, AFTER_DRAIN = false;
-    struct P { const float* xin; float* out; const float* gate; bf16_t* xg; float* rss; const float* ng; const float* nmod; float gs; int has; };
+    static constexpr bool PERM = true, AFTER_DRAIN = false;
+    struct P { const bf16_t* xinb; float* out; bf16_t* outb; const float* gate; float* rss; float gs; int flags; };
     const PG8_LAS P* pp;
     __device__ __forceinline__ void operator()(const f32x4 (&acc)[2][2][4][2], const Unit& u, int wr, int wc, int fr, int fq) const {
-        const float* xin = pp->xin; float* out = pp->out; const float* gate = pp->gate; bf16_t* xg = pp->xg; float* rss = pp->rss; const float* ng = pp->ng; const float* nmod = pp->nmod;
-        const float gs = pp->gs; const int has = pp->has;
+#define PG8_GAS __attribute__((address_space(1)))
+        const PG8_GAS bf16_t* xinb = (const PG8_GAS bf16_t*)pp->xinb; PG8_GAS float* out = (PG8_GAS float*)pp->out; PG8_GAS bf16_t* outb = (PG8_GAS bf16_t*)pp->outb; const PG8_GAS float* gate = (const PG8_GAS float*)pp->gate;
+        PG8_GAS float* rss = (PG8_GAS float*)pp->rss; const float gs = pp->gs; const int flags = pp->flags; const bool has = flags & 1, outf = flags & 4;
         const int b = (u.pm * BM) >> 13;
-        const float* gp = gate + (size_t)b * 9216;
-        const int row0 = u.pm * BM + wr * 64 + fr, col0 = u.pn * BM + wc * 32 + 4 * fq;
-        f32x4 gv[2][2], Gn[2][2];
+        const PG8_GAS float* gp = gate + (size_t)b * 9216;
+        const int row0 = u.pm * BM + wr * 64 + fr, col0 = u.pn * BM + wc * 32 + 8 * fq;
+        f32x4 gv[2][2];
 #pragma unroll
         for (int bj = 0; bj < 2; ++bj)
 #pragma unroll
-            for (int n = 0; n < 2; ++n) { gv[bj][n] = *(const f32x4*)(gp + col0 + bj * HALF + n * 16) * gs;
-                Gn[bj][n] = *(const f32x4*)(ng + col0 + bj * HALF + n * 16) * (*(const f32x4*)(nmod + (size_t)b * 9216 + 1024 + col0 + bj * HALF + n * 16) + 1.0f); }
-#pragma unroll
-        for (int ai = 0; ai < 2; ++ai)
+            for (int n = 0; n < 2; ++n) gv[bj][n] = *(const PG8_GAS f32x4*)(gp + col0 + bj * HALF + n * 4) * gs;
+#pragma unroll
+        for (int ai = 0; ai < 2; ++ai) {
+            u32x4 xa[2][4][2];
+#pragma unroll
+            for (int m = 0; m < 4; ++m)
+#pragma unroll
+                for (int bj = 0; bj < 2; ++bj) xa[ai][m][bj] = *(const PG8_GAS u32x4*)(xinb + (size_t)(row0 + ai * HALF + m * 16) * 1024 + col0 + bj * HALF);
 #pragma unroll
             for (int m = 0; m < 4; ++m) { const int row = row0 + ai * HALF + m * 16; const size_t off = (size_t)row * 1024 + col0; float ss = 0.f;
 #pragma unroll
-                for (int bj = 0; bj < 2; ++bj)
-#pragma unroll
-                    for (int n = 0; n < 2; ++n) { const f32x4 xv = *(const f32x4*)(xin + off + bj * HALF + n * 16); const f32x4 o = xv + gv[bj][n] * acc[ai][bj][m][n];
-                        *(f32x4*)(out + off + bj * HALF + n * 16) = o;
-                        if (has) { const f32x4 y = o * Gn[bj][n]; u32x2 w; w.x = cvt_pk_bf16(y[0], y[1]); w.y = cvt_pk_bf16(y[2], y[3]); *(u32x2*)(xg + off + bj * HALF + n * 16) = w;
-                            ss += (o[0] * o[0] + o[1] * o[1]) + (o[2] * o[2] + o[3] * o[3]); } }
+                for (int bj = 0; bj < 2; ++bj) {
+                    const u32x4 t = xa[ai][m][bj];
+                    const f32x4 x0 = (f32x4){__uint_as_float(t.x << 16), __uint_as_float(t.x & 0xffff0000u), __uint_as_float(t.y << 16), __uint_as_float(t.y & 0xffff0000u)};
+                    const f32x4 x1 = (f32x4){__uint_as_float(t.z << 16), __uint_as_float(t.z & 0xffff0000u), __uint_as_float(t.w << 16), __uint_as_float(t.w & 0xffff0000u)};
+                    const f32x4 o0 = x0 + gv[bj][0] * acc[ai][bj][m][0], o1 = x1 + gv[bj][1] * acc[ai][bj][m][1];
+                    if (outf) { *(PG8_GAS f32x4*)(out + off + bj * HALF) = o0; *(PG8_GAS f32x4*)(out + off + bj * HALF + 4) = o1; }
+                    else { u32x4 w; w.x = cvt_pk_bf16(o0[0], o0[1]); w.y = cvt_pk_bf16(o0[2], o0[3]); w.z = cvt_pk_bf16(o1[0], o1[1]); w.w = cvt_pk_bf16(o1[2], o1[3]); *(PG8_GAS u32x4*)(outb + off + bj * HALF) = w; }
+                    if (has) { ss += ((o0[0] * o0[0] + o0[1] * o0[1]) + (o0[2] * o0[2] + o0[3] * o0[3])) + ((o1[0] * o1[0] + o1[1] * o1[1]) + (o1[2] * o1[2] + o1[3] * o1[3])); } }
                 if (has) { ss += __shfl_xor(ss, 16); ss += __shfl_xor(ss, 32);
-                    if (fq == 0) __hip_atomic_fetch_add(rss + row, ss, __ATOMIC_RELAXED, __HIP_MEMORY_SCOPE_AGENT); } }
+                    if (fq == 0) __hip_atomic_fetch_add((float*)(rss + row), ss, __ATOMIC_RELAXED, __HIP_MEMORY_SCOPE_AGENT); } }
+            asm volatile("" ::: "memory"); }
     }
 };
 template <class Epi, class Sched, bool ALIGN_EPI = false, bool SP2 = false>
@@ -179,7 +205,7 @@
 #pragma unroll
                 for (int n = 0; n < 2; ++n) acc[a][b][m][n] = (f32x4){0.f, 0.f, 0.f, 0.f};
     bf16x8 At[4][2], B0[2][2], B1[2][2];
-    const char* cA = (const char*)g.A + (size_t)cur.pm * tstep; const char* cB = (const char*)g.Bt + (size_t)cur.pn * tstep;
+    const char* cA = (const char*)g.A + (size_t)cur.pm * tstep; const char* cB = (const char*)g.Bt + (size_t)cur.pn * tstep + (size_t)(cur.pm >> 5) * g.bstride;
     S.a_ready(cur);
     if constexpr (SP2) {
         PG8_STAGE(PG8_SB(0, 0), cB, voffB); PG8_STAGE(PG8_SB(0, 1), cB + hstep, voffB); PG8_STAGE(PG8_SA(0, 0), cA, voffA); PG8_STAGE(PG8_SA(0, 1), cA + hstep, voffA);
@@ -196,7 +222,7 @@
     }
     for (;;) {
         const bool has_next = S.next(ui + 1, nxt);
-        const char* nA = has_next ? (const char*)g.A + (size_t)nxt.pm * tstep : cA; const char* nB = has_next ? (const char*)g.Bt + (size_t)nxt.pn * tstep : cB;
+        const char* nA = has_next ? (const char*)g.A + (size_t)nxt.pm * tstep : cA; const char* nB = has_next ? (const char*)g.Bt + (size_t)nxt.pn * tstep + (size_t)(nxt.pm >> 5) * g.bstride : cB;
         for (int t = 0; t < nt; t += 2) {
             const bool last = (t == nt - 2);
             const char* a1 = cA + (size_t)(t + 1) * kstep;
@@ -278,24 +304,24 @@
 constexpr int NWAVES = 8, NTHR = 512;
 constexpr size_t MiB = 1u << 20;
 constexpr size_t WS_MOD = 0;
-constexpr size_t WS_W = 2 * MiB;
-constexpr size_t W1_BYTES = (size_t)2 * FF * DM * 2, W2_BYTES = (size_t)DM * FF * 2, WIN_BYTES = (size_t)INC * DM * 2, WOUT_BYTES = (size_t)DM * DM * 2;
-constexpr size_t LW_W1 = 0, LW_W2 = 2 * W1_BYTES, LW_WIN = LW_W2 + 2 * W2_BYTES, LW_WOUT = LW_WIN + WIN_BYTES, LW_BYTES = LW_WOUT + WOUT_BYTES;
-static_assert(WS_W + DEPTH * LW_BYTES <= 88 * MiB, "weights");
-constexpr size_t WS_H = 88 * MiB;
-constexpr size_t WS_YC = 152 * MiB;
-constexpr size_t WS_ACT = 216 * MiB;
-constexpr size_t WS_QKV = WS_ACT + 96 * MiB;
-constexpr size_t WS_O23 = 408 * MiB;
-constexpr size_t WS_LSE = 472 * MiB;
-constexpr size_t WS_CTL = 474 * MiB, CTL_BYTES = 16384;
+constexpr size_t WS_ST = MiB / 2;
+constexpr size_t WS_GT = 3 * MiB / 4;
+constexpr size_t WS_CTL = 1 * MiB, CTL_BYTES = 16384;
 constexpr int NSW = 2 * FF;
 constexpr size_t WS_SW = WS_CTL + CTL_BYTES, SW_BYTES = (size_t)DEPTH * 3 * NB * NSW * 4;
 constexpr size_t WS_RSS = WS_SW + SW_BYTES, RSS_BYTES = (size_t)DEPTH * 3 * M * 4;
 constexpr size_t ZERO_BYTES = CTL_BYTES + SW_BYTES + RSS_BYTES;
-constexpr size_t WS_ST = 476 * MiB;
-static_assert(WS_CTL + ZERO_BYTES <= WS_ST, "zeroed region");
-constexpr size_t WS_END = 477 * MiB;
+constexpr size_t WS_W = 5 * MiB / 2;
+static_assert(WS_CTL + ZERO_BYTES <= WS_W, "zeroed region");
+constexpr size_t W1_BYTES = (size_t)2 * FF * DM * 2, W2_BYTES = (size_t)DM * FF * 2, WIN_BYTES = (size_t)INC * DM * 2, WOUT_BYTES = (size_t)DM * DM * 2;
+constexpr size_t LW_W1 = 0, LW_WIN = 2 * NB * W1_BYTES, LW_W2 = LW_WIN + NB * WIN_BYTES, LW_WOUT = LW_W2 + 2 * W2_BYTES, LW_BYTES = LW_WOUT + WOUT_BYTES;
+static_assert(WS_W + DEPTH * LW_BYTES <= 253 * MiB, "weights");
+constexpr size_t WS_ACT = 253 * MiB;
+constexpr size_t WS_QKV = WS_ACT + 96 * MiB;
+constexpr size_t WS_XB = 445 * MiB;
+constexpr size_t WS_LSE = 509 * MiB;
+constexpr size_t WS_END = 511 * MiB;
+constexpr size_t OUT_O23 = 0, OUT_YC = 64 * MiB;
 constexpr int RING_BYTES = 131072, WSCR_OFF = RING_BYTES, MISC_OFF = RING_BYTES + NWAVES * 512, LDS_BYTES = MISC_OFF + 256;
 
 __device__ __forceinline__ float bf_lo(unsigned u) { return __uint_as_float(u << 16); }
@@ -312,35 +338,56 @@
 __device__ __forceinline__ void mod_phase(const In& I, unsigned char* ws, LAS unsigned char* lds, int tid, int lane, int wave) {
     LAS float* sc = (LAS float*)(lds + 69632);
     LAS float* red = (LAS float*)(lds + 69632 + 16384);
-    float* mod = (float*)(ws + WS_MOD); float* ST = (float*)(ws + WS_ST);
+    float* mod = (float*)(ws + WS_MOD); float* ST = (float*)(ws + WS_ST); float* GT = (float*)(ws + WS_GT);
     for (int i = tid; i < NB * DM; i += NTHR) { const float v = I.c[i]; sc[i] = v / (1.0f + __expf(-v)); }
     __syncthreads();
-    for (int it = blockIdx.x; it < DEPTH * (MODW / 64); it += gridDim.x) {
-        const int l = it / (MODW / 64), j0 = (it % (MODW / 64)) * 64;
-        const float* wp = I.w_ada + (size_t)l * DM * MODW + j0 + lane;
-        float a0 = 0.f, a1 = 0.f, a2 = 0.f, a3 = 0.f; const int k0 = wave * 128;
-#pragma unroll 8
-        for (int k = k0; k < k0 + 128; ++k) { const float w = wp[(size_t)k * MODW]; a0 += sc[k] * w; a1 += sc[DM + k] * w; a2 += sc[2 * DM + k] * w; a3 += sc[3 * DM + k] * w; }
-        red[(wave * 4 + 0) * 64 + lane] = a0; red[(wave * 4 + 1) * 64 + lane] = a1; red[(wave * 4 + 2) * 64 + lane] = a2; red[(wave * 4 + 3) * 64 + lane] = a3;
+    typedef float f32x2 __attribute__((ext_vector_type(2)));
+    for (int it = blockIdx.x; it < DEPTH * (MODW / 72); it += gridDim.x) {
+        const int l = it / (MODW / 72), j0 = (it % (MODW / 72)) * 72;
+        const int ln = lane < 36 ? lane : 35;
+        const float* wp = I.w_ada + (size_t)l * DM * MODW + j0 + 2 * ln;
+        f32x2 a0 = {0.f, 0.f}, a1 = a0, a2 = a0, a3 = a0; const int k0 = wave * 128;
+#pragma unroll 16
+        for (int k = k0; k < k0 + 128; ++k) { const f32x2 w = *(const f32x2*)(wp + (size_t)k * MODW); a0 += w * sc[k]; a1 += w * sc[DM + k]; a2 += w * sc[2 * DM + k]; a3 += w * sc[3 * DM + k]; }
+        if (lane < 36) { LAS float* rp = red + wave * 4 * 72 + 2 * lane; rp[0] = a0.x; rp[1] = a0.y; rp[72] = a1.x; rp[73] = a1.y; rp[144] = a2.x; rp[145] = a2.y; rp[216] = a3.x; rp[217] = a3.y; }
         __syncthreads();
-        if (tid < 256) { const int b = tid >> 6, cl = tid & 63; float s = 0.f;
-#pragma unroll
-            for (int w = 0; w < 8; ++w) s += red[(w * 4 + b) * 64 + cl];
+        if (tid < 288) { const int b = tid / 72, cl = tid % 72; float s = 0.f;
+#pragma unroll
+            for (int w = 0; w < 8; ++w) s += red[(w * 4 + b) * 72 + cl];
             const int j = j0 + cl; const float v = s + I.b_ada[(size_t)l * MODW + j];
             mod[(size_t)(l * NB + b) * MODW + j] = v;
-            const int sub = j / 3072, jj = j % 3072; if (jj < DM) ST[((size_t)(l * 3 + sub) * DM + jj) * NB + b] = v; }
+            const int sub = j / 3072, jj = j % 3072; if (jj < DM) ST[((size_t)(l * 3 + sub) * DM + jj) * NB + b] = v;
+            else if (jj < 2 * DM) GT[((size_t)(l * 3 + sub) * DM + jj - DM) * NB + b] = I.norm_g[(size_t)(l * 3 + sub) * DM + jj - DM] * (1.0f + v); }
         __syncthreads();
     }
 }
-__device__ __forceinline__ void transpose_item(const float* W, int K, int N, bf16_t* WT, int k0, int src_n0, int dst_n0, LAS float* scr, int lane, const float* st, float* sw) {
-#pragma unroll 8
-    for (int i = 0; i < 32; ++i) { const int kk = 2 * i + (lane >> 5); scr[kk * 33 + (lane & 31)] = W[(size_t)(k0 + kk) * N + src_n0 + (lane & 31)]; }
+__device__ __forceinline__ void transpose_item(const float* W, int K, int N, bf16_t* WT, int k0, int src_n0, int dst_n0, LAS float* scr, int lane, const float* st, float* sw, const float* gt, size_t cstride) {
+    { f32x4 v[8]; const int c4 = lane & 7, kr = lane >> 3;
+#pragma unroll
+        for (int i = 0; i < 8; ++i) v[i] = *(const f32x4*)(W + (size_t)(k0 + 8 * i + kr) * N + src_n0 + 4 * c4);
+#pragma unroll
+        for (int i = 0; i < 8; ++i) { LAS float* d = scr + (8 * i + kr) * 33 + 4 * c4; d[0] = v[i].x; d[1] = v[i].y; d[2] = v[i].z; d[3] = v[i].w; } }
     asm volatile("s_waitcnt lgkmcnt(0)" ::: "memory");
     const int c = lane & 7;
-#pragma unroll
-    for (int j = 0; j < 4; ++j) { const int n = (lane >> 3) + 8 * j; const LAS float* s = scr + (8 * c) * 33 + n;
-        u32x4 o; o.x = cvt_pk_bf16(s[0 * 33], s[1 * 33]); o.y = cvt_pk_bf16(s[2 * 33], s[3 * 33]); o.z = cvt_pk_bf16(s[4 * 33], s[5 * 33]); o.w = cvt_pk_bf16(s[6 * 33], s[7 * 33]);
-        *(u32x4*)(WT + (size_t)(dst_n0 + n) * K + k0 + 8 * c) = o; }
+    if (!gt) {
+#pragma unroll
+        for (int j = 0; j < 4; ++j) { const int n = (lane >> 3) + 8 * j; const LAS float* s = scr + (8 * c) * 33 + n;
+            u32x4 o; o.x = cvt_pk_bf16(s[0 * 33], s[1 * 33]); o.y = cvt_pk_bf16(s[2 * 33], s[3 * 33]); o.z = cvt_pk_bf16(s[4 * 33], s[5 * 33]); o.w = cvt_pk_bf16(s[6 * 33], s[7 * 33]);
+            *(u32x4*)(WT + (size_t)(dst_n0 + n) * K + k0 + 8 * c) = o; }
+    } else {
+        f32x4 gk[8];
+#pragma unroll
+        for (int i = 0; i < 8; ++i) gk[i] = *(const f32x4*)(gt + (size_t)(k0 + 8 * c + i) * NB);
+#pragma unroll
+        for (int j = 0; j < 4; ++j) { const int n = (lane >> 3) + 8 * j; const LAS float* s = scr + (8 * c) * 33 + n;
+            float w[8];
+#pragma unroll
+            for (int i = 0; i < 8; ++i) w[i] = s[i * 33];
+#pragma unroll
+            for (int b = 0; b < NB; ++b) {
+                u32x4 o; o.x = cvt_pk_bf16(w[0] * gk[0][b], w[1] * gk[1][b]); o.y = cvt_pk_bf16(w[2] * gk[2][b], w[3] * gk[3][b]); o.z = cvt_pk_bf16(w[4] * gk[4][b], w[5] * gk[5][b]); o.w = cvt_pk_bf16(w[6] * gk[6][b], w[7] * gk[7][b]);
+                *(u32x4*)(WT + (size_t)b * cstride + (size_t)(dst_n0 + n) * K + k0 + 8 * c) = o; } }
+    }
     if (st) { const int n = lane & 31, hf = lane >> 5; f32x4 a4 = {0.f, 0.f, 0.f, 0.f};
 #pragma unroll 8
         for (int i = 0; i < 32; ++i) { const int kk = hf * 32 + i; a4 += *(const f32x4*)(st + (size_t)(k0 + kk) * NB) * scr[kk * 33 + n]; }
@@ -351,10 +398,10 @@
             for (int b = 0; b < 4; ++b) __hip_atomic_fetch_add(sw + (size_t)b * NSW + dst_n0 + n, a4[b], __ATOMIC_RELAXED, __HIP_MEMORY_SCOPE_AGENT); } }
     asm volatile("s_waitcnt lgkmcnt(0)" ::: "memory");
 }
-__device__ __forceinline__ void weights_phase(const In& I, unsigned char* ws, LAS unsigned char* lds, int tid, int lane, int wave) {
+__device__ __forceinline__ void weights_phase(const In& I, unsigned char* ws, LAS unsigned char* lds, int tid, int lane, int wave, float* SW) {
     LAS float* scr = (LAS float*)(lds + wave * 8448);
     const int gw = blockIdx.x * NWAVES + wave, NGW = gridDim.x * NWAVES;
-    const float* ST = (const float*)(ws + WS_ST); float* SW = (float*)(ws + WS_SW);
+    const float* ST = (const float*)(ws + WS_ST); const float* GT = (const float*)(ws + WS_GT);
     constexpr int I_W1 = (DM / 64) * (2 * FF / 32), I_W2 = (FF / 64) * (DM / 32), I_WIN = (DM / 64) * (INC / 32), I_WOUT = (DM / 64) * (DM / 32);
     constexpr int I_LAYER = 2 * I_W1 + 2 * I_W2 + I_WIN + I_WOUT;
     for (int it = gw; it < DEPTH * I_LAYER; it += NGW) {
@@ -362,41 +409,49 @@
         unsigned char* lw = ws + WS_W + (size_t)l * LW_BYTES;
         if (r < 2 * I_W1) { const int f = r / I_W1; r %= I_W1; const int nblk = 2 * FF / 32, kb = r / nblk, nb = r % nblk, n0 = nb * 32;
             const int pn = n0 >> 8, bj = (n0 >> 7) & 1, i = n0 & 127, sub = 2 * f;
-            transpose_item(I.w1 + (size_t)(l * 2 + f) * DM * 2 * FF, DM, 2 * FF, (bf16_t*)(lw + LW_W1 + f * W1_BYTES), kb * 64, bj * FF + 128 * pn + i, n0, scr, lane,
-                           ST + (size_t)(l * 3 + sub) * DM * NB, SW + (size_t)(l * 3 + sub) * NB * NSW); continue; }
+            transpose_item(I.w1 + (size_t)(l * 2 + f) * DM * 2 * FF, DM, 2 * FF, (bf16_t*)(lw + LW_W1 + (size_t)f * NB * W1_BYTES), kb * 64, bj * FF + 128 * pn + i, n0, scr, lane,
+                           ST + (size_t)(l * 3 + sub) * DM * NB, SW + (size_t)(l * 3 + sub) * NB * NSW, GT + (size_t)(l * 3 + sub) * DM * NB, W1_BYTES / 2); continue; }
         r -= 2 * I_W1;
         if (r < 2 * I_W2) { const int f = r / I_W2; r %= I_W2; const int nblk = DM / 32, kb = r / nblk, nb = r % nblk;
-            transpose_item(I.w2 + (size_t)(l * 2 + f) * FF * DM, FF, DM, (bf16_t*)(lw + LW_W2 + f * W2_BYTES), kb * 64, nb * 32, nb * 32, scr, lane, nullptr, nullptr); continue; }
+            transpose_item(I.w2 + (size_t)(l * 2 + f) * FF * DM, FF, DM, (bf16_t*)(lw + LW_W2 + f * W2_BYTES), kb * 64, nb * 32, nb * 32, scr, lane, nullptr, nullptr, nullptr, 0); continue; }
         r -= 2 * I_W2;
         if (r < I_WIN) { const int nblk = INC / 32, kb = r / nblk, nb = r % nblk, n0 = nb * 32; const int pn = n0 >> 8, bj = (n0 >> 7) & 1, wc = (n0 >> 5) & 3;
-            transpose_item(I.w_in + (size_t)l * DM * INC, DM, INC, (bf16_t*)(lw + LW_WIN), kb * 64, 256 * pn + 64 * wc + 32 * bj, n0, scr, lane,
-                           ST + (size_t)(l * 3 + 1) * DM * NB, SW + (size_t)(l * 3 + 1) * NB * NSW); continue; }
+            const int srcn = pn < 8 ? 256 * pn + 64 * wc + 32 * bj : (bj ? 2560 : 2048) + 128 * (pn - 8) + 32 * wc;
+            transpose_item(I.w_in + (size_t)l * DM * INC, DM, INC, (bf16_t*)(lw + LW_WIN), kb * 64, srcn, n0, scr, lane,
+                           ST + (size_t)(l * 3 + 1) * DM * NB, SW + (size_t)(l * 3 + 1) * NB * NSW, GT + (size_t)(l * 3 + 1) * DM * NB, WIN_BYTES / 2); continue; }
         r -= I_WIN;
         { const int nblk = DM / 32, kb = r / nblk, nb = r % nblk;
-            transpose_item(I.w_out + (size_t)l * DM * DM, DM, DM, (bf16_t*)(lw + LW_WOUT), kb * 64, nb * 32, nb * 32, scr, lane, nullptr, nullptr); }
-    }
-    const float* mod = (const float*)(ws + WS_MOD); bf16_t* XG = (bf16_t*)(ws + WS_H); float* RSS = (float*)(ws + WS_RSS);
+            transpose_item(I.w_out + (size_t)l * DM * DM, DM, DM, (bf16_t*)(lw + LW_WOUT), kb * 64, nb * 32, nb * 32, scr, lane, nullptr, nullptr, nullptr, 0); }
+    }
+    bf16_t* XB = (bf16_t*)(ws + WS_XB); float* RSS = (float*)(ws + WS_RSS);
     for (int chunk = gw; chunk < M / 16; chunk += NGW) {
-        const int row0 = chunk * 16, b = row0 >> 13;
-        const float* mp = mod + (size_t)b * MODW;
-        f32x4 G[4];
-#pragma unroll
-        for (int j = 0; j < 4; ++j) { const int c = 4 * lane + 256 * j; G[j] = *(const f32x4*)(I.norm_g + c) * (*(const f32x4*)(mp + DM + c) + 1.0f); }
-        for (int r = 0; r < 16; ++r) {
-            const f32x4* xr = (const f32x4*)(I.x + (size_t)(row0 + r) * DM) + lane;
-            f32x4 v[4]; float ssq = 0.f;
-#pragma unroll
-            for (int j = 0; j < 4; ++j) { v[j] = xr[64 * j]; ssq += (v[j].x * v[j].x + v[j].y * v[j].y) + (v[j].z * v[j].z + v[j].w * v[j].w); }
-            ssq = wave_sum(ssq);
-            if (lane == 0) RSS[row0 + r] = ssq;
-            u32x2* o8 = (u32x2*)(XG + (size_t)(row0 + r) * DM) + lane;
-#pragma unroll
-            for (int j = 0; j < 4; ++j) { const f32x4 o = v[j] * G[j]; u32x2 w; w.x = cvt_pk_bf16(o.x, o.y); w.y = cvt_pk_bf16(o.z, o.w); o8[64 * j] = w; }
+        const int row0 = chunk * 16;
+        for (int r4 = 0; r4 < 16; r4 += 4) {
+            f32x4 v[4][4];
+#pragma unroll
+            for (int q = 0; q < 4; ++q) { const f32x4* xr = (const f32x4*)(I.x + (size_t)(row0 + r4 + q) * DM) + lane;
+#pragma unroll
+                for (int j = 0; j < 4; ++j) v[q][j] = xr[64 * j]; }
+#pragma unroll
+            for (int q = 0; q < 4; ++q) { float ssq = 0.f;
+#pragma unroll
+                for (int j = 0; j < 4; ++j) ssq += (v[q][j].x * v[q][j].x + v[q][j].y * v[q][j].y) + (v[q][j].z * v[q][j].z + v[q][j].w * v[q][j].w);
+                ssq = wave_sum(ssq);
+                if (lane == 0) RSS[row0 + r4 + q] = ssq;
+                u32x2* x8 = (u32x2*)(XB + (size_t)(row0 + r4 + q) * DM) + lane;
+#pragma unroll
+                for (int j = 0; j < 4; ++j) { u32x2 xw; xw.x = cvt_pk_bf16(v[q][j].x, v[q][j].y); xw.y = cvt_pk_bf16(v[q][j].z, v[q][j].w); x8[64 * j] = xw; } }
         }
     }
 }
 
 __device__ __forceinline__ int crow(int i, int hi) { return (i & 3) + 8 * (i >> 2) + 4 * hi; }
+__device__ __forceinline__ u32x4 pair16(u32x2 wa, u32x2 wb) {
+    const auto r0 = __builtin_amdgcn_permlane32_swap(wa.x, wb.x, false, false);
+    const auto r1 = __builtin_amdgcn_permlane32_swap(wa.y, wb.y, false, false);
+    return (u32x4){r0[0], r1[0], r0[1], r1[1]};
+}
+__device__ __forceinline__ int tpos(int t) { return (t & ~2047) | ((t & 15) << 7) | ((t & 2047) >> 4); }
 typedef short v4i16_t __attribute__((ext_vector_type(4)));
 __device__ __forceinline__ s16x4 vtr(LAS const unsigned char* p) { return __builtin_bit_cast(s16x4, __builtin_amdgcn_ds_read_tr16_b64_v4i16((LAS v4i16_t*)p)); }
 
@@ -407,126 +462,170 @@
     else { const int bh = it >> 6; t.br = 0; t.dil = 1; t.r = 0; t.nb = it & 63; t.b = bh >> 3; t.h = bh & 7; }
     return t;
 }
-__device__ __forceinline__ void attn_load(const bf16_t* proj, const AttnItem& t, u32x4 (&kv)[8], u32x4 (&vv)[8], int tid) {
-    const int th = tid & 255;
-    const bf16_t* kb = proj + (size_t)((NB + t.b) * NH + t.h) * SEQ * HD;
-#pragma unroll
-    for (int c = 0; c < 8; ++c) { const int idx = th + 256 * c, j = idx >> 3, ch = idx & 7; const int sidx = (t.nb - 1) * 128 + j;
-        if (sidx >= 0) { const bf16_t* p = kb + ((size_t)sidx * t.dil + t.r) * HD + ch * 8; kv[c] = *(const u32x4*)p; vv[c] = *(const u32x4*)(p + (size_t)NB * NH * SEQ * HD); }
-        else { kv[c] = (u32x4){0u, 0u, 0u, 0u}; vv[c] = (u32x4){0u, 0u, 0u, 0u}; } }
+__device__ __forceinline__ void attn_load(const bf16_t* proj, const AttnItem& t, u32x4 (&kv)[6], u32x4 (&vv)[6], int tid) {
+    const int nb0 = t.nb & ~1;
+    const bf16_t* kb = proj + (size_t)NB * NH * SEQ * HD + (size_t)(t.b * NH + t.h) * SEQ * 2 * HD;
+#pragma unroll
+    for (int c = 0; c < 6; ++c) { const int idx = tid + 512 * c, j = idx >> 3, ch = idx & 7; const int sidx = (nb0 - 1) * 128 + j;
+        const int sj = sidx >= 0 ? sidx : sidx + 128;
+        const bf16_t* p = kb + (size_t)tpos(sj * t.dil + t.r) * 2 * HD + ch * 8; kv[c] = *(const u32x4*)p; vv[c] = *(const u32x4*)(p + HD); }
 }
 __device__ __forceinline__ void attn_load_q(const bf16_t* proj, const AttnItem& t, bf16x8 (&qf)[4], int lane, int wid) {
     const int w = wid & 3, r32 = lane & 31, hi = lane >> 5;
-    const size_t qrow = (size_t)(t.b * NH + t.h) * SEQ + (size_t)(t.nb * 128 + 32 * w + r32) * t.dil + t.r;
+    const size_t qrow = (size_t)(t.b * NH + t.h) * SEQ + tpos((t.nb * 128 + 32 * w + r32) * t.dil + t.r);
 #pragma unroll
     for (int ks = 0; ks < 4; ++ks) qf[ks] = *(const bf16x8*)(proj + qrow * HD + 16 * ks + 8 * hi);
 }
-__device__ __forceinline__ void attn_stage(LAS unsigned char* lds, const u32x4 (&kv)[8], const u32x4 (&vv)[8], int tid, int wid) {
-    const int th = tid & 255; LAS unsigned char* Kl = lds + (wid >> 2) * 65536; LAS unsigned char* Vl = Kl + 32768;
-#pragma unroll
-    for (int c = 0; c < 8; ++c) { const int idx = th + 256 * c, j = idx >> 3, ch = idx & 7;
+__device__ __forceinline__ void attn_stage(LAS unsigned char* lds, const u32x4 (&kv)[6], const u32x4 (&vv)[6], int tid, int wid) {
+    LAS unsigned char* Kl = lds; LAS unsigned char* Vl = lds + 49152;
+#pragma unroll
+    for (int c = 0; c < 6; ++c) { const int idx = tid + 512 * c, j = idx >> 3, ch = idx & 7;
         *(LAS u32x4*)(Kl + j * 128 + ((ch ^ ((j >> 1) & 7)) * 16)) = kv[c];
         *(LAS u32x4*)(Vl + j * 128 + (((ch >> 2) ^ ((j >> 1) & 1)) * 64) + (ch & 3) * 16) = vv[c]; }
 }
-template <bool FINAL>
-__device__ __forceinline__ void attn_compute(LAS unsigned char* lds, const bf16_t* proj, const AttnItem& t, const AttnItem& nxt, bool more, bf16x8 (&qf)[4], bf16_t* o23, float* lse23, bf16_t* ycat, int lane, int wid) {
-    const int w = wid & 3, r32 = lane & 31, hi = lane >> 5;
-    LAS unsigned char* Kl = lds + (wid >> 2) * 65536; LAS unsigned char* Vl = Kl + 32768;
-    const int nb = t.nb;
-    f32x16 o[2];
-#pragma unroll
-    for (int d = 0; d < 2; ++d) o[d] = (f32x16){0.f, 0.f, 0.f, 0.f, 0.f, 0.f, 0.f, 0.f, 0.f, 0.f, 0.f, 0.f, 0.f, 0.f, 0.f, 0.f};
+template <int T0, int NT, bool FIRST>
+__device__ __forceinline__ void attn_group(LAS const unsigned char* Kl, LAS const unsigned char* Vl, const bf16x8 (&qf)[4], f32x16 (&o)[2], float& mx, float& l, int nb, int w, int lane) {
+    const int r32 = lane & 31, hi = lane >> 5;
+    f32x16 s[NT];
+#pragma unroll
+    for (int t = 0; t < NT; ++t) { const float z = (T0 + t < 4 && nb == 0 && w + T0 + t < 4) ? NEGBIG : 0.f;
+        s[t] = (f32x16){z, z, z, z, z, z, z, z, z, z, z, z, z, z, z, z}; }
+    {
+        LAS const unsigned char* kp = Kl + (32 * (w + T0) + r32) * 128;
+        const int sw = (r32 >> 1) & 7;
+#pragma unroll
+        for (int ks = 0; ks < 4; ++ks) {
+            bf16x8 kf[NT];
+#pragma unroll
+            for (int t = 0; t < NT; ++t) kf[t] = *(LAS const bf16x8*)(kp + t * 4096 + (((2 * ks + hi) ^ sw) * 16));
+#pragma unroll
+            for (int t = 0; t < NT; ++t) s[t] = __builtin_amdgcn_mfma_f32_32x32x16_bf16(kf[t], qf[ks], s[t], 0, 0, 0);
+        }
+    }
+#pragma unroll
+    for (int t = 0; t < NT; ++t) {
+        const int tt = T0 + t;
+        if (tt == 0) {
+#pragma unroll
+            for (int i = 0; i < 16; ++i) if (crow(i, hi) < r32) s[t][i] = NEGBIG; }
+        if (tt == 4) {
+#pragma unroll
+            for (int i = 0; i < 16; ++i) if (crow(i, hi) > r32) s[t][i] = NEGBIG; }
+    }
+    float m0 = s[0][0], m1 = s[0][1], m2 = s[0][2], m3 = s[0][3];
+#pragma unroll
+    for (int t = 0; t < NT; ++t)
+#pragma unroll
+        for (int i = 0; i < 16; i += 4) { m0 = fmaxf(m0, s[t][i]); m1 = fmaxf(m1, s[t][i + 1]); m2 = fmaxf(m2, s[t][i + 2]); m3 = fmaxf(m3, s[t][i + 3]); }
+    float gm = fmaxf(fmaxf(m0, m1), fmaxf(m2, m3));
+    gm = fmaxf(gm, __shfl_xor(gm, 32));
+    if (FIRST) mx = gm;
+    else { const float mn = fmaxf(mx, gm); const float f = __builtin_amdgcn_exp2f(mx - mn); l *= f; mx = mn;
+#pragma unroll
+        for (int d = 0; d < 2; ++d)
+#pragma unroll
+            for (int i = 0; i < 16; ++i) o[d][i] *= f; }
+    float l0 = 0.f, l1 = 0.f, l2 = 0.f, l3 = 0.f;
+#pragma unroll
+    for (int t = 0; t < NT; ++t)
+#pragma unroll
+        for (int i = 0; i < 16; i += 4) {
+            const float p0 = __builtin_amdgcn_exp2f(s[t][i] - mx), p1 = __builtin_amdgcn_exp2f(s[t][i + 1] - mx), p2 = __builtin_amdgcn_exp2f(s[t][i + 2] - mx), p3 = __builtin_amdgcn_exp2f(s[t][i + 3] - mx);
+            s[t][i] = p0; s[t][i + 1] = p1; s[t][i + 2] = p2; s[t][i + 3] = p3; l0 += p0; l1 += p1; l2 += p2; l3 += p3; }
+    l += (l0 + l1) + (l2 + l3);
     const int i16 = lane & 15, q4 = i16 >> 2, p4 = i16 & 3, blk = (lane >> 4) & 1;
-    float mx = NEGBIG, l = 0.f;
-#pragma unroll
-    for (int tt = 4; tt >= 0; --tt) {
-        if (nb == 0 && w + tt < 4) continue;
-        const int kvrow = 32 * (w + tt) + r32;
-        f32x16 sc = {0.f, 0.f, 0.f, 0.f, 0.f, 0.f, 0.f, 0.f, 0.f, 0.f, 0.f, 0.f, 0.f, 0.f, 0.f, 0.f};
-#pragma unroll
-        for (int ks = 0; ks < 4; ++ks) { const bf16x8 kf = *(LAS const bf16x8*)(Kl + kvrow * 128 + (((2 * ks + hi) ^ ((kvrow >> 1) & 7)) * 16)); sc = __builtin_amdgcn_mfma_f32_32x32x16_bf16(kf, qf[ks], sc, 0, 0, 0); }
-        if (tt == 4) {
-#pragma unroll
-            for (int i = 0; i < 16; ++i) if (crow(i, hi) > r32) sc[i] = NEGBIG; }
-        if (tt == 0) {
-#pragma unroll
-            for (int i = 0; i < 16; ++i) if (crow(i, hi) < r32) sc[i] = NEGBIG; }
-        float tm = sc[0];
-#pragma unroll
-        for (int i = 1; i < 16; ++i) tm = fmaxf(tm, sc[i]);
-        tm = fmaxf(tm, __shfl_xor(tm, 32));
-        const float mn = fmaxf(mx, tm);
-        if (tt != 4) { const float f = __builtin_amdgcn_exp2f(mx - mn); l *= f;
-#pragma unroll
-            for (int d = 0; d < 2; ++d)
-#pragma unroll
-                for (int i = 0; i < 16; ++i) o[d][i] *= f; }
-        mx = mn;
-#pragma unroll
-        for (int i = 0; i < 16; ++i) { const float p = __builtin_amdgcn_exp2f(sc[i] - mx); sc[i] = p; l += p; }
+    LAS const unsigned char* vb = Vl + (32 * (w + T0) + 4 * hi + q4) * 128 + 32 * blk + 8 * p4;
+    const int vsw = ((q4 >> 1) & 1) * 64;
+#pragma unroll
+    for (int t = 0; t < NT; ++t)
 #pragma unroll
         for (int s2 = 0; s2 < 2; ++s2) {
-            u32x4 pw; pw.x = cvt_pk_bf16(sc[8 * s2 + 0], sc[8 * s2 + 1]); pw.y = cvt_pk_bf16(sc[8 * s2 + 2], sc[8 * s2 + 3]);
-            pw.z = cvt_pk_bf16(sc[8 * s2 + 4], sc[8 * s2 + 5]); pw.w = cvt_pk_bf16(sc[8 * s2 + 6], sc[8 * s2 + 7]);
+            u32x4 pw; pw.x = cvt_pk_bf16(s[t][8 * s2 + 0], s[t][8 * s2 + 1]); pw.y = cvt_pk_bf16(s[t][8 * s2 + 2], s[t][8 * s2 + 3]);
+            pw.z = cvt_pk_bf16(s[t][8 * s2 + 4], s[t][8 * s2 + 5]); pw.w = cvt_pk_bf16(s[t][8 * s2 + 6], s[t][8 * s2 + 7]);
             const bf16x8 pf = __builtin_bit_cast(bf16x8, pw);
-            const int kvr = 32 * (w + tt) + 16 * s2 + 4 * hi + q4;
 #pragma unroll
             for (int d = 0; d < 2; ++d) {
-                LAS const unsigned char* vp = Vl + kvr * 128 + ((d ^ ((q4 >> 1) & 1)) * 64) + 32 * blk + 8 * p4;
+                LAS const unsigned char* vp = vb + (t * 32 + s2 * 16) * 128 + ((d * 64) ^ vsw);
                 const s16x4 lo = vtr(vp), hi4 = vtr(vp + 8 * 128);
                 const bf16x8 vf = (bf16x8){lo[0], lo[1], lo[2], lo[3], hi4[0], hi4[1], hi4[2], hi4[3]};
                 o[d] = __builtin_amdgcn_mfma_f32_32x32x16_bf16(vf, pf, o[d], 0, 0, 0);
             }
         }
-    }
+}
+template <bool FINAL>
+__device__ __forceinline__ void attn_compute(LAS unsigned char* lds, const bf16_t* proj, const AttnItem& t, const AttnItem& nxt, bool more, bf16x8 (&qf)[4], bf16_t* o23, float* lse23, bf16_t* ycat, int lane, int wid) {
+    const int w = wid & 3, r32 = lane & 31, hi = lane >> 5;
+    LAS unsigned char* Kl = lds + (wid >> 2) * 16384; LAS unsigned char* Vl = Kl + 49152;
+    const int nb = t.nb;
+    const int tok = (nb * 128 + 32 * w + r32) * t.dil + t.r;
+    const size_t qrow = (size_t)t.b * SEQ + tok, hrow = (size_t)(t.b * NH + t.h) * SEQ + tpos(tok);
+    float l2 = 0.f, l3 = 0.f; u32x2 a2[8], a3[8];
+    if (FINAL) { l2 = lse23[hrow]; l3 = lse23[(size_t)M * NH + hrow];
+        const bf16_t* o2 = o23 + hrow * HD + 4 * hi; const bf16_t* o3 = o2 + (size_t)M * AW;
+#pragma unroll
+        for (int i = 0; i < 8; ++i) { a2[i] = *(const u32x2*)(o2 + 32 * (i >> 2) + 8 * (i & 3)); a3[i] = *(const u32x2*)(o3 + 32 * (i >> 2) + 8 * (i & 3)); } }
+    f32x16 o[2];
+#pragma unroll
+    for (int d = 0; d < 2; ++d) o[d] = (f32x16){0.f, 0.f, 0.f, 0.f, 0.f, 0.f, 0.f, 0.f, 0.f, 0.f, 0.f, 0.f, 0.f, 0.f, 0.f, 0.f};
+    float mx = NEGBIG, l = 0.f;
+    attn_group<2, 3, true>(Kl, Vl, qf, o, mx, l, nb, w, lane);
+    attn_group<0, 2, false>(Kl, Vl, qf, o, mx, l, nb, w, lane);
     l += __shfl_xor(l, 32);
-    if (more) attn_load_q(proj, nxt, qf, lane, wid);
+    attn_load_q(proj, nxt, qf, lane, wid);
     const float lse = mx + __builtin_amdgcn_logf(l);
-    const int tok = (nb * 128 + 32 * w + r32) * t.dil + t.r;
-    const size_t qrow = (size_t)t.b * SEQ + tok, hrow = (size_t)(t.b * NH + t.h) * SEQ + tok;
     if (!FINAL) {
         const float c1 = 1.0f / l;
         if (hi == 0) lse23[(size_t)t.br * M * NH + hrow] = lse;
-        bf16_t* ob = o23 + ((size_t)t.br * M * NH + hrow) * HD + 4 * hi;
+        bf16_t* ob = o23 + ((size_t)t.br * M * NH + hrow) * HD + 8 * hi;
 #pragma unroll
         for (int d = 0; d < 2; ++d)
 #pragma unroll
-            for (int g = 0; g < 4; ++g) { u32x2 wv; wv.x = cvt_pk_bf16(o[d][4 * g] * c1, o[d][4 * g + 1] * c1); wv.y = cvt_pk_bf16(o[d][4 * g + 2] * c1, o[d][4 * g + 3] * c1); *(u32x2*)(ob + 32 * d + 8 * g) = wv; }
+            for (int g = 0; g < 4; g += 2) { u32x2 wa, wb;
+                wa.x = cvt_pk_bf16(o[d][4 * g] * c1, o[d][4 * g + 1] * c1); wa.y = cvt_pk_bf16(o[d][4 * g + 2] * c1, o[d][4 * g + 3] * c1);
+                wb.x = cvt_pk_bf16(o[d][4 * g + 4] * c1, o[d][4 * g + 5] * c1); wb.y = cvt_pk_bf16(o[d][4 * g + 6] * c1, o[d][4 * g + 7] * c1);
+                *(u32x4*)(ob + 32 * d + 8 * g) = pair16(wa, wb); }
     } else {
-        const float l2 = lse23[hrow], l3 = lse23[(size_t)M * NH + hrow];
         const float mm = fmaxf(lse, fmaxf(l2, l3));
         const float e1 = __builtin_amdgcn_exp2f(lse - mm), e2 = __builtin_amdgcn_exp2f(l2 - mm), e3 = __builtin_amdgcn_exp2f(l3 - mm);
         const float inv = 1.0f / (e1 + e2 + e3);
         const float c1 = e1 * inv / l, c2 = e2 * inv, c3 = e3 * inv;
-        const bf16_t* o2 = o23 + hrow * HD + 4 * hi; const bf16_t* o3 = o2 + (size_t)M * AW;
-        bf16_t* yo = ycat + qrow * DM + t.h * HD + 4 * hi;
+        bf16_t* yo = ycat + qrow * DM + t.h * HD + 8 * hi;
 #pragma unroll
         for (int d = 0; d < 2; ++d)
 #pragma unroll
-            for (int g = 0; g < 4; ++g) { const u32x2 a2 = *(const u32x2*)(o2 + 32 * d + 8 * g), a3 = *(const u32x2*)(o3 + 32 * d + 8 * g);
-                u32x2 wv;
-                wv.x = cvt_pk_bf16(c1 * o[d][4 * g] + c2 * bf_lo(a2.x) + c3 * bf_lo(a3.x), c1 * o[d][4 * g + 1] + c2 * bf_hi(a2.x) + c3 * bf_hi(a3.x));
-                wv.y = cvt_pk_bf16(c1 * o[d][4 * g + 2] + c2 * bf_lo(a2.y) + c3 * bf_lo(a3.y), c1 * o[d][4 * g + 3] + c2 * bf_hi(a2.y) + c3 * bf_hi(a3.y));
-                *(u32x2*)(yo + 32 * d + 8 * g) = wv; }
+            for (int g = 0; g < 4; g += 2) { u32x2 wp[2];
+#pragma unroll
+                for (int e = 0; e < 2; ++e) { const int gg = g + e; const u32x2 b2 = a2[4 * d + gg], b3 = a3[4 * d + gg];
+                    wp[e].x = cvt_pk_bf16(c1 * o[d][4 * gg] + c2 * bf_lo(b2.x) + c3 * bf_lo(b3.x), c1 * o[d][4 * gg + 1] + c2 * bf_hi(b2.x) + c3 * bf_hi(b3.x));
+                    wp[e].y = cvt_pk_bf16(c1 * o[d][4 * gg + 2] + c2 * bf_lo(b2.y) + c3 * bf_lo(b3.y), c1 * o[d][4 * gg + 3] + c2 * bf_hi(b2.y) + c3 * bf_hi(b3.y)); }
+                *(u32x4*)(yo + 32 * d + 8 * g) = pair16(wp[0], wp[1]); }
     }
 }
 template <bool FINAL>
 __device__ __forceinline__ void attn_phase(LAS unsigned char* lds, const bf16_t* proj, bf16_t* o23, float* lse23, bf16_t* ycat, int tid, int lane, int wid) {
-    constexpr int NR = FINAL ? 1024 : 2048;
-    int R = blockIdx.x; if (R >= NR) return;
-    u32x4 kv[8], vv[8]; bf16x8 qf[4];
-    AttnItem cur = attn_decode<FINAL>(R, wid);
+    constexpr int NR = FINAL ? 1024 : 2048, RB = FINAL ? 32 : 64;
+    const int G = gridDim.x, J = G >> 3, xcd = blockIdx.x & 7, jj = blockIdx.x >> 3;
+    const bool affine = (G & 7) == 0 && J > 0 && (RB % J) == 0;
+    const int SPB = affine ? RB / J : 1, NS = affine ? 4 * SPB : (NR - (int)blockIdx.x + G - 1) / G;
+    auto round_of = [&](int t) -> int {
+        if (!affine) return (int)blockIdx.x + t * G;
+        const int sidx = t / SPB, rr = jj + J * (t % SPB), bh = 4 * xcd + sidx;
+        return FINAL ? bh * 32 + rr : (rr >> 5) * 1024 + bh * 32 + (rr & 31); };
+    if (NS <= 0) return;
+    int t = 0;
+    u32x4 kv[6], vv[6]; bf16x8 qf[4];
+    AttnItem cur = attn_decode<FINAL>(round_of(0), wid);
     attn_load(proj, cur, kv, vv, tid); attn_load_q(proj, cur, qf, lane, wid);
     for (;;) {
         attn_stage(lds, kv, vv, tid, wid);
-        __syncthreads();
-        const int Rn = R + gridDim.x; const bool more = Rn < NR;
-        AttnItem nxt = cur;
-        if (more) { nxt = attn_decode<FINAL>(Rn, wid); attn_load(proj, nxt, kv, vv, tid); }
+        asm volatile("s_waitcnt lgkmcnt(0)\n\ts_barrier" ::: "memory");
+        const bool more = t + 1 < NS;
+        const AttnItem nxt = attn_decode<FINAL>(round_of(more ? t + 1 : t), wid);
+        attn_load(proj, nxt, kv, vv, tid);
         attn_compute<FINAL>(lds, proj, cur, nxt, more, qf, o23, lse23, ycat, lane, wid);
-        __syncthreads();
+        asm volatile("s_waitcnt lgkmcnt(0)\n\ts_barrier" ::: "memory");
         if (!more) break;
-        cur = nxt; R = Rn;
+        cur = nxt; ++t;
     }
 }
 __device__ __forceinline__ void conv_phase(const bf16_t* proj, bf16_t* ycat, const float* cw, const float* cb, int tid) {
@@ -540,18 +639,18 @@
 #pragma unroll
         for (int e = 0; e < 8; ++e) { p1[e] = 0.f; p2[e] = 0.f; }
         if (t0 >= 2) {
-            const bf16_t* p = proj + (size_t)(row0 - 2) * 1536 + c0;
-            const u32x4 ga = *(const u32x4*)(p + 512), ua = *(const u32x4*)(p + 1024), gb1 = *(const u32x4*)(p + 1536 + 512), ub1 = *(const u32x4*)(p + 1536 + 1024);
-#pragma unroll
-            for (int e = 0; e < 4; ++e) { p2[2 * e] = bf_lo(ga[e]) * bf_lo(ua[e]); p2[2 * e + 1] = bf_hi(ga[e]) * bf_hi(ua[e]); p1[2 * e] = bf_lo(gb1[e]) * bf_lo(ub1[e]); p1[2 * e + 1] = bf_hi(gb1[e]) * bf_hi(ub1[e]); }
+            const bf16_t* p = proj + (size_t)(row0 - 2) * 1024 + 512 + c0;
+            const u32x4 pa = *(const u32x4*)p, pb = *(const u32x4*)(p + 1024);
+#pragma unroll
+            for (int e = 0; e < 4; ++e) { p2[2 * e] = bf_lo(pa[e]); p2[2 * e + 1] = bf_hi(pa[e]); p1[2 * e] = bf_lo(pb[e]); p1[2 * e + 1] = bf_hi(pb[e]); }
         }
 #pragma unroll 4
         for (int rr = 0; rr < 16; ++rr) {
-            const bf16_t* p = proj + (size_t)(row0 + rr) * 1536 + c0;
-            const u32x4 gb = *(const u32x4*)p, gc = *(const u32x4*)(p + 512), uu = *(const u32x4*)(p + 1024);
+            const bf16_t* p = proj + (size_t)(row0 + rr) * 1024 + c0;
+            const u32x4 gb = *(const u32x4*)p, pc = *(const u32x4*)(p + 512);
             float p0[8], y[8];
 #pragma unroll
-            for (int e = 0; e < 4; ++e) { p0[2 * e] = bf_lo(gc[e]) * bf_lo(uu[e]); p0[2 * e + 1] = bf_hi(gc[e]) * bf_hi(uu[e]); }
+            for (int e = 0; e < 4; ++e) { p0[2 * e] = bf_lo(pc[e]); p0[2 * e + 1] = bf_hi(pc[e]); }
 #pragma unroll
             for (int e = 0; e < 8; ++e) y[e] = w2[e] * p0[e] + w1[e] * p1[e] + w0[e] * p2[e] + bb[e];
             u32x4 o;
@@ -563,7 +662,6 @@
         }
     }
 }
-
 
 #define XB_TMO      128
 #define XB_XCNT(j)  (256  + 64 * (j))
@@ -658,47 +756,52 @@
     if (threadIdx.x < 16) MISC[threadIdx.x] = 0u;
     __syncthreads();
     XcdBarrier bar; bar.bar = (unsigned*)(ws + WS_CTL); bar.x = 0; bar.st = nullptr;
-    if (a.ph_hi - a.ph_lo > 1) bar = xcd_barrier_post((unsigned*)(ws + WS_CTL), MISC + 8);
-    float* mod = (float*)(ws + WS_MOD);
-    bf16_t* XG = (bf16_t*)(ws + WS_H); bf16_t* YC = (bf16_t*)(ws + WS_YC); bf16_t* ACT = (bf16_t*)(ws + WS_ACT);
-    bf16_t* QKVb = (bf16_t*)(ws + WS_QKV);
-    bf16_t* O23 = (bf16_t*)(ws + WS_O23); float* LSE = (float*)(ws + WS_LSE);
-    float* SW = (float*)(ws + WS_SW); float* RSS = (float*)(ws + WS_RSS);
-    for (int ph_ = a.ph_lo; ph_ < a.ph_hi; ++ph_) {
+    if (a.ph_hi - a.ph_lo > 1 && a.ph_lo >= 0) bar = xcd_barrier_post((unsigned*)(ws + WS_CTL), MISC + 8);
+    for (int ph_ = a.ph_lo < 0 ? 0 : a.ph_lo; ph_ < a.ph_hi; ++ph_) {
         int ph = ph_; asm volatile("" : "+s"(ph));
-        int nrep = ph < 2 ? 1 : ((PROBE_DUP_MASK >> ((ph - 2) % 8)) & 1) + 1; asm volatile("" : "+s"(nrep));
+        int nrep = ph < 2 ? ((PROBE_DUP_MASK >> 8) & 1) + 1 : ((PROBE_DUP_MASK >> ((ph - 2) % 8)) & 1) + 1;
+        if (ph == 3 && ((PROBE_DUP_MASK >> 9) & 1)) nrep = 2;
+        asm volatile("" : "+s"(nrep));
         for (int rep = 0; rep < nrep; ++rep) {
         asm volatile("" : "+s"(ph));
         int wave = wave0; asm volatile("" : "+s"(wave));
         int lane = (int)__builtin_amdgcn_mbcnt_hi(~0u, __builtin_amdgcn_mbcnt_lo(~0u, 0u)); asm volatile("" : "+v"(lane));
         const int tid = wave * 64 + lane;
+        size_t wz = 0; asm volatile("" : "+s"(wz));
+        unsigned char* ws = a.ws + wz;
+        float* mod = (float*)(ws + WS_MOD);
+        unsigned char* ob = (unsigned char*)a.out + wz;
+        bf16_t* YC = (bf16_t*)(ob + OUT_YC); bf16_t* ACT = (bf16_t*)(ws + WS_ACT);
+        bf16_t* QKVb = (bf16_t*)(ws + WS_QKV); bf16_t* XB = (bf16_t*)(ws + WS_XB);
+        bf16_t* O23 = (bf16_t*)(ob + OUT_O23); float* LSE = (float*)(ws + WS_LSE);
+        float* SW = (float*)(ws + WS_SW); float* RSS = (float*)(ws + WS_RSS);
         if (ph == 0) { mod_phase(a.in, ws, lds, tid, lane, wave); }
-        else if (ph == 1) { weights_phase(a.in, ws, lds, tid, lane, wave); }
+        else if (ph == 1) { weights_phase(a.in, ws, lds, tid, lane, wave, (float*)(ws + WS_SW)); }
         else {
             const int q = ph - 2, L = q / 8, k = q % 8;
             unsigned char* lw = ws + WS_W + (size_t)L * LW_BYTES;
             const float* lmod = mod + (size_t)L * NB * MODW;
             if (k == 0 || k == 6) {
                 const int f = k == 6, sub = 2 * f;
-                pg8::Gemm g{XG, (const bf16_t*)(lw + LW_W1 + f * W1_BYTES), M, 2 * FF, DM}; pg8::StaticOrder S; S.init(M, 2 * FF, gridDim.x, blockIdx.x);
+                pg8::Gemm g{XB, (const bf16_t*)(lw + LW_W1 + (size_t)f * NB * W1_BYTES), M, 2 * FF, DM, W1_BYTES}; pg8::StaticOrder S; S.init(M, 2 * FF, gridDim.x, blockIdx.x);
                 pg8::EpiSwiglu E{ACT, FF, RSS + (size_t)(L * 3 + sub) * M, SW + (size_t)(L * 3 + sub) * NB * NSW};
                 pg8::gemm_phase<pg8::EpiSwiglu, pg8::StaticOrder, true, true>(lds, tid, g, S, E);
             } else if (k == 1 || k == 7 || k == 5) {
                 const int f = k == 7, sub = k == 1 ? 0 : (k == 5 ? 1 : 2);
-                const float* xcur = (L == 0 && k == 1) ? a.in.x : a.out;
+                const bool last = (L == DEPTH - 1 && k == 7);
                 const bf16_t* A = k == 5 ? YC : ACT; const bf16_t* Bt = k == 5 ? (const bf16_t*)(lw + LW_WOUT) : (const bf16_t*)(lw + LW_W2 + f * W2_BYTES);
-                pg8::Gemm g{A, Bt, M, DM, k == 5 ? DM : FF}; pg8::StaticOrder S; S.init(M, DM, gridDim.x, blockIdx.x);
+                pg8::Gemm g{A, Bt, M, DM, k == 5 ? DM : FF, 0}; pg8::StaticOrder S; S.init(M, DM, gridDim.x, blockIdx.x);
                 const int nn = L * 3 + sub + 1;
                 const bool has = nn < DEPTH * 3; const int ni = has ? nn : 0;
                 LAS pg8::EpiResid::P* pp = (LAS pg8::EpiResid::P*)(lds + MISC_OFF + 64);
-                if (tid == 0) { pp->xin = xcur; pp->out = a.out; pp->gate = lmod + sub * 3 * DM + 2 * DM; pp->xg = XG; pp->rss = RSS + (size_t)ni * M; pp->ng = a.in.norm_g + (size_t)ni * DM;
-                    pp->nmod = mod + (size_t)(ni / 3) * NB * MODW + (ni % 3) * 3 * DM; pp->gs = k == 5 ? 1.0f : 0.5f; pp->has = has ? 1 : 0; }
+                if (tid == 0) { pp->xinb = XB; pp->out = a.out; pp->outb = XB; pp->gate = lmod + sub * 3 * DM + 2 * DM; pp->rss = RSS + (size_t)ni * M;
+                    pp->gs = k == 5 ? 1.0f : 0.5f; pp->flags = (has ? 1 : 0) | (last ? 4 : 0); }
                 __syncthreads();
                 pg8::EpiResid E{pp};
                 pg8::gemm_phase<pg8::EpiResid, pg8::StaticOrder, true, true>(lds, tid, g, S, E);
             } else if (k == 2) {
-                pg8::Gemm g{XG, (const bf16_t*)(lw + LW_WIN), M, INC, DM}; pg8::StaticOrder S; S.init(M, INC, gridDim.x, blockIdx.x);
-                pg8::EpiWin E{ACT, 1536, QKVb, a.in.q_g + L * HD, a.in.k_g + L * HD, QSCALE, RSS + (size_t)(L * 3 + 1) * M, SW + (size_t)(L * 3 + 1) * NB * NSW};
+                pg8::Gemm g{XB, (const bf16_t*)(lw + LW_WIN), M, INC, DM, WIN_BYTES}; pg8::StaticOrder S; S.init(M, INC, gridDim.x, blockIdx.x);
+                pg8::EpiWin E{ACT, 1024, QKVb, a.in.q_g + L * HD, a.in.k_g + L * HD, QSCALE, RSS + (size_t)(L * 3 + 1) * M, SW + (size_t)(L * 3 + 1) * NB * NSW};
                 pg8::gemm_phase<pg8::EpiWin, pg8::StaticOrder, true, true>(lds, tid, g, S, E);
             } else if (k == 3) {
                 attn_phase<false>(lds, QKVb, O23, LSE, nullptr, tid, lane, wave);
@@ -708,7 +811,7 @@
             }
         }
         __syncthreads(); }
-        if (ph_ + 1 < a.ph_hi) { if (ph_ == 0) grid.sync(); else xcd_barrier(bar); }
+        if (ph_ + 1 < a.ph_hi) { if (a.ph_lo < 0) grid.sync(); else xcd_barrier(bar); }
     }
 }
 
```
